# Performance work log

Hardware: AMD Instinct MI355X
Metric: run time of the kernel (lower is better)

## Reference

```python
"""Two layers of a hybrid decoder trunk with parallel gated token mixers.

Input  x: (BATCH, SEQ, D_MODEL) float32. Output: (BATCH, SEQ, D_MODEL).
Sixteen learned meta tokens are prepended. They sit at the end of a leading
partial block of length BLOCK, so the real tokens keep their block
boundaries. The meta tokens are dropped from the output. Each layer:
  h = RMSNorm_pre(x)
  one combined input projection -> [attn q,k,v,gate | ret q,k,v,gate |
                                    conv B,C,x,gate | 3 merge gates]
  A: sliding-window GQA (window 128) with per-head sinks + shared T5 bias
  B: multi-scale retention, chunkwise recurrent form
  C: short gated conv  B * conv3(C * x_in)
  each branch times SiLU(gate), projected to D_MODEL (stacked projection),
  merged by per-channel sigmoid gates, then one output projection
  x = x + RMSNorm_post(merged)
"""
import math
import jax, jax.numpy as jnp
from jax import lax
import numpy as np

D_MODEL = 1024
BATCH = 16
SEQ = 2048
DEPTH = 2

N_META = 16
BLOCK = 128
PAD_FRONT = BLOCK - N_META

ATT_HEADS = 8
ATT_KV_HEADS = 2
ATT_HEAD_DIM = 64
ATT_WIDTH = ATT_HEADS * ATT_HEAD_DIM
ATT_KV_WIDTH = ATT_KV_HEADS * ATT_HEAD_DIM
WINDOW = 128
N_BUCKETS = 32
MAX_EXACT = N_BUCKETS // 2
MAX_DISTANCE = 128

RET_HEADS = 4
RET_HEAD_DIM = 128
RET_WIDTH = RET_HEADS * RET_HEAD_DIM
ROT_BASE = 10000.0

CONV_WIDTH = 512
CONV_K = 3

N_BRANCH = 3
BRANCH_WIDTH = 512
SPLITS = (ATT_WIDTH, ATT_KV_WIDTH, ATT_KV_WIDTH, ATT_WIDTH,
          RET_WIDTH, RET_WIDTH, RET_WIDTH, RET_WIDTH,
          CONV_WIDTH, CONV_WIDTH, CONV_WIDTH, CONV_WIDTH,
          N_BRANCH * D_MODEL)
PROJ_WIDTH = 8448
RMS_EPS = 1e-6
GN_EPS = 1e-6
NEG_INF = -1e30


def _split_points():
    return [int(v) for v in np.cumsum(SPLITS)[:-1]]


def rms_norm(x, g):
    xf = x.astype(jnp.float32)
    y = xf * lax.rsqrt(jnp.mean(xf * xf, axis=-1, keepdims=True) + RMS_EPS)
    return (y * g.astype(jnp.float32)).astype(x.dtype)


def t5_causal_bucket(dist):
    n = jnp.maximum(dist, 0)
    nf = jnp.maximum(n, 1).astype(jnp.float32)
    large = MAX_EXACT + (jnp.log(nf / MAX_EXACT) / math.log(MAX_DISTANCE / MAX_EXACT)
                         * (N_BUCKETS - MAX_EXACT)).astype(jnp.int32)
    large = jnp.minimum(large, N_BUCKETS - 1)
    return jnp.where(n < MAX_EXACT, n, large)


def sliding_window_attention(q, k, v, sinks, rel_bias, valid):
    B, Lp = q.shape[0], q.shape[1]
    nc = Lp // BLOCK
    G = ATT_HEADS // ATT_KV_HEADS
    qb = q.reshape(B, nc, BLOCK, ATT_KV_HEADS, G, ATT_HEAD_DIM)

    def band(t):
        tb = t.reshape((B, nc, BLOCK) + t.shape[2:])
        prev = jnp.concatenate([jnp.zeros_like(tb[:, :1]), tb[:, :-1]], axis=1)
        return jnp.concatenate([prev, tb], axis=2)

    kb, vb = band(k), band(v)
    vblk = valid.reshape(nc, BLOCK)
    vprev = jnp.concatenate([jnp.zeros_like(vblk[:1]), vblk[:-1]], axis=0)
    valid_band = jnp.concatenate([vprev, vblk], axis=1)

    r = jnp.arange(BLOCK)[:, None]
    c = jnp.arange(2 * BLOCK)[None, :]
    dist = BLOCK + r - c
    in_window = (dist >= 0) & (dist < WINDOW)
    bias = rel_bias[t5_causal_bucket(dist)]
    bias = bias.reshape(BLOCK, 2 * BLOCK, ATT_KV_HEADS, G).transpose(2, 3, 0, 1).astype(jnp.float32)
    mask = in_window[None] & valid_band[:, None, :]

    s = jnp.einsum('bnqhgd,bnkhd->bnhgqk', qb, kb).astype(jnp.float32) * (ATT_HEAD_DIM ** -0.5) + bias
    s = jnp.where(mask[None, :, None, None], s, NEG_INF)
    sink = sinks.astype(jnp.float32).reshape(ATT_KV_HEADS, G)[None, None, :, :, None, None]
    m = jnp.maximum(jnp.max(s, axis=-1, keepdims=True), sink)
    p = jnp.exp(s - m)
    denom = jnp.sum(p, axis=-1, keepdims=True) + jnp.exp(sink - m)
    p = (p / denom).astype(v.dtype)
    o = jnp.einsum('bnhgqk,bnkhd->bnqhgd', p, vb)
    return o.reshape(B, Lp, ATT_WIDTH)


def rotate(t, pos):
    half = t.shape[-1] // 2
    theta = 1.0 / (ROT_BASE ** jnp.linspace(0.0, 1.0, half, dtype=jnp.float32))
    ang = pos.astype(jnp.float32)[:, None] * theta[None, :]
    cos = jnp.cos(ang)[None, :, None, :]
    sin = jnp.sin(ang)[None, :, None, :]
    t1, t2 = t[..., :half].astype(jnp.float32), t[..., half:].astype(jnp.float32)
    return jnp.concatenate([t1 * cos - t2 * sin, t1 * sin + t2 * cos], axis=-1).astype(t.dtype)


def retention(q, k, v, valid, pos):
    B, Lp = q.shape[0], q.shape[1]
    nc = Lp // BLOCK
    q = rotate(q, pos)
    k = rotate(k, pos) * (RET_HEAD_DIM ** -0.5)
    k = k * valid[None, :, None, None].astype(k.dtype)
    log_gamma = jnp.log1p(-(2.0 ** (-5.0 - jnp.arange(RET_HEADS, dtype=jnp.float32))))
    i = jnp.arange(BLOCK, dtype=jnp.float32)
    diff = i[:, None] - i[None, :]
    decay = jnp.where(diff[None] >= 0, jnp.exp(diff[None] * log_gamma[:, None, None]), 0.0)
    zeta = jnp.exp((BLOCK - 1 - i)[None, :] * log_gamma[:, None])
    xi = jnp.exp((i + 1)[None, :] * log_gamma[:, None])
    gamma_chunk = jnp.exp(BLOCK * log_gamma)[None, :, None, None]

    shp = (B, nc, BLOCK, RET_HEADS, RET_HEAD_DIM)
    qc, kc, vc = q.reshape(shp), k.reshape(shp), v.reshape(shp)
    inner_s = jnp.einsum('bnihd,bnjhd->bnhij', qc, kc) * decay
    inner = jnp.einsum('bnhij,bnjhe->bnihe', inner_s, vc)
    chunk_kv = jnp.einsum('bnjhd,bnjhe,hj->nbhde', kc, vc, zeta)

    def step(state, kv):
        return gamma_chunk * state + kv, state

    _, prev_states = lax.scan(step, jnp.zeros_like(chunk_kv[0]), chunk_kv)
    cross = jnp.einsum('bnihd,nbhde,hi->bnihe', qc, prev_states, xi)
    o = (inner + cross).astype(jnp.float32)
    mu = jnp.mean(o, axis=-1, keepdims=True)
    var = jnp.mean(jnp.square(o - mu), axis=-1, keepdims=True)
    o = (o - mu) * lax.rsqrt(var + GN_EPS)
    return o.reshape(B, Lp, RET_WIDTH).astype(q.dtype)


def short_conv_mixer(b_gate, c_gate, x_in, conv_w, valid):
    u = c_gate * x_in * valid[None, :, None].astype(x_in.dtype)
    y = lax.conv_general_dilated(u, conv_w[:, None, :].astype(u.dtype), window_strides=(1,),
                                 padding=[(CONV_K - 1, 0)],
                                 dimension_numbers=('NWC', 'WIO', 'NWC'),
                                 feature_group_count=CONV_WIDTH)
    return b_gate * y


def hybrid_layer(x, valid, pos, rel_bias, g_pre, w_in, conv_w, sinks, w_branch, w_out, g_post):
    B, Lp, _ = x.shape
    h = rms_norm(x, g_pre)
    proj = h @ w_in
    (aq, ak, av, ag, rq, rk, rv, rg, cb, cc, cx, cg, merge) = jnp.split(proj, _split_points(), axis=-1)

    ya = sliding_window_attention(aq.reshape(B, Lp, ATT_HEADS, ATT_HEAD_DIM),
                                  ak.reshape(B, Lp, ATT_KV_HEADS, ATT_HEAD_DIM),
                                  av.reshape(B, Lp, ATT_KV_HEADS, ATT_HEAD_DIM),
                                  sinks, rel_bias, valid) * jax.nn.silu(ag)
    yr = retention(rq.reshape(B, Lp, RET_HEADS, RET_HEAD_DIM),
                   rk.reshape(B, Lp, RET_HEADS, RET_HEAD_DIM),
                   rv.reshape(B, Lp, RET_HEADS, RET_HEAD_DIM), valid, pos) * jax.nn.silu(rg)
    yc = short_conv_mixer(cb, cc, cx, conv_w, valid) * jax.nn.silu(cg)

    branches = jnp.stack([ya, yr, yc], axis=2)
    branch_out = jnp.einsum('blgc,gcd->blgd', branches, w_branch)
    gates = jax.nn.sigmoid(merge.reshape(B, Lp, N_BRANCH, D_MODEL))
    mixed = jnp.sum(gates * branch_out, axis=2) @ w_out
    return x + rms_norm(mixed, g_post).astype(x.dtype)


def setup_inputs(seed: int = 0) -> dict:
    key = jax.random.key(seed)
    ks = jax.random.split(key, 10)
    f32 = jnp.float32
    x = jax.random.normal(ks[0], (BATCH, SEQ, D_MODEL), f32)
    meta_tokens = jax.random.normal(ks[1], (N_META, D_MODEL), f32)
    rel_bias = 0.1 * jax.random.normal(ks[2], (N_BUCKETS, ATT_HEADS), f32)
    norm_pre = 1.0 + 0.01 * jax.random.normal(ks[3], (DEPTH, D_MODEL), f32)
    w_in = jax.random.normal(ks[4], (DEPTH, D_MODEL, PROJ_WIDTH), f32) * (D_MODEL ** -0.5)
    conv_w = jax.random.normal(ks[5], (DEPTH, CONV_K, CONV_WIDTH), f32) * (CONV_K ** -0.5)
    attn_sinks = 0.5 * jax.random.normal(ks[6], (DEPTH, ATT_HEADS), f32)
    w_branch = jax.random.normal(ks[7], (DEPTH, N_BRANCH, BRANCH_WIDTH, D_MODEL), f32) * (BRANCH_WIDTH ** -0.5)
    w_out = jax.random.normal(ks[8], (DEPTH, D_MODEL, D_MODEL), f32) * (D_MODEL ** -0.5)
    norm_post = 1.0 + 0.01 * jax.random.normal(ks[9], (DEPTH, D_MODEL), f32)
    return {"x": x, "meta_tokens": meta_tokens, "rel_bias": rel_bias, "norm_pre": norm_pre,
            "w_in": w_in, "conv_w": conv_w, "attn_sinks": attn_sinks, "w_branch": w_branch,
            "w_out": w_out, "norm_post": norm_post}


def reference(x, meta_tokens, rel_bias, norm_pre, w_in, conv_w, attn_sinks, w_branch, w_out, norm_post):
    B, S, _ = x.shape
    pad = jnp.zeros((B, PAD_FRONT, D_MODEL), x.dtype)
    meta = jnp.broadcast_to(meta_tokens[None].astype(x.dtype), (B, N_META, D_MODEL))
    h = jnp.concatenate([pad, meta, x], axis=1)
    idx = jnp.arange(PAD_FRONT + N_META + S)
    valid = idx >= PAD_FRONT
    pos = idx - PAD_FRONT
    for l in range(DEPTH):
        h = hybrid_layer(h, valid, pos, rel_bias, norm_pre[l], w_in[l], conv_w[l],
                         attn_sinks[l], w_branch[l], w_out[l], norm_post[l])
    return h[:, PAD_FRONT + N_META:]
```

## Files before the change

### kernel.hip

```cpp
#include <hip/hip_runtime.h>
#include <cstdio>
#include <cstdint>
#include <cmath>
namespace pg8 {
#define PG8_LAS __attribute__((address_space(3)))
typedef unsigned short bf16_t;
typedef short bf16x8 __attribute__((ext_vector_type(8)));
typedef float f32x4 __attribute__((ext_vector_type(4)));
typedef unsigned u32x4 __attribute__((ext_vector_type(4)));
constexpr int BM = 256, BK = 64, HALF = 128, HTB = HALF * BK * 2  , STAGE_BYTES = 8 * HTB, NXCD = 8, WGM = 8;

__host__ __device__ __forceinline__ int lds_byte(int r, int c) { const int st = (r >> 4) * 2 + (c >> 5), rr = r & 15, cc = c & 31, ob = rr * 64 + cc * 2; return st * 1024 + (ob ^ (((ob >> 9) & 1) << 5)); }
__host__ __device__ __forceinline__ void stage_rc(int b, int& R, int& C) { const int st = b / 1024, sb = b % 1024, swz = sb ^ (((sb >> 9) & 1) << 5); R = (st >> 1) * 16 + swz / 64; C = (st & 1) * 32 + (swz % 64) / 2; }
__host__ __device__ __forceinline__ int perm32(int rho) { const int n = rho >> 4, i = rho & 15; return 8 * (i >> 2) + 4 * n + (i & 3); }

struct Unit { int pm, pn; };
struct Gemm { const bf16_t* A; const bf16_t* Bt; int M, N, K; };

struct StaticOrder {
    int nM, nN, nwg, G, c;
    __host__ __device__ void init(int M, int N, int G_, int c_) { nM = M / BM; nN = N / BM; nwg = nM * nN; G = G_; c = c_; }
    __host__ __device__ bool next(int i, Unit& u) const {
        const long L = (long)i * G + c; if (L >= nwg) return false;
        int wgid = (int)L; { const int q = nwg / NXCD, r = nwg % NXCD, xcd = wgid % NXCD, off = wgid / NXCD; wgid = (xcd < r ? xcd * (q + 1) : r * (q + 1) + (xcd - r) * q) + off; }
        const int nig = WGM * nN, gid = wgid / nig, fm = gid * WGM, gsz = (nM - fm) < WGM ? (nM - fm) : WGM;
        u.pm = fm + ((wgid % nig) % gsz); u.pn = (wgid % nig) / gsz; return true;
    }
    __device__ __forceinline__ void a_ready(const Unit&) const {}
    __device__ __forceinline__ void done(const Unit&) const {}
};


typedef __bf16 bf16x2n __attribute__((ext_vector_type(2))); typedef float f32x2n __attribute__((ext_vector_type(2)));
__device__ __forceinline__ unsigned cvt_pk_bf16(float lo, float hi) { const f32x2n v = {lo, hi}; return __builtin_bit_cast(unsigned, __builtin_convertvector(v, bf16x2n)); }
__device__ __forceinline__ float bflo(unsigned w) { return __uint_as_float(w << 16); }
__device__ __forceinline__ float bfhi(unsigned w) { return __uint_as_float(w & 0xffff0000u); }

struct EpiF32 {
    static constexpr bool PERM = false, AFTER_DRAIN = false, MID = false;
    float* C; int ldc;
    __device__ __forceinline__ void operator()(const f32x4 (&acc)[2][2][4][2], const Unit& u, int wr, int wc, int fr, int fq) const {
        const int row0 = u.pm * BM + wr * 64 + fr, col0 = u.pn * BM + wc * 32 + 4 * fq;
#pragma unroll
        for (int ai = 0; ai < 2; ++ai)
#pragma unroll
            for (int m = 0; m < 4; ++m) { float* rowp = C + (size_t)(row0 + ai * HALF + m * 16) * ldc + col0;
#pragma unroll
                for (int bj = 0; bj < 2; ++bj)
#pragma unroll
                    for (int n = 0; n < 2; ++n) *(f32x4*)(rowp + bj * HALF + n * 16) = acc[ai][bj][m][n]; }
    }
};
struct EpiBf16 {
    static constexpr bool PERM = true, AFTER_DRAIN = false, MID = false;
    bf16_t* O; int ldc;
    __device__ __forceinline__ void operator()(const f32x4 (&acc)[2][2][4][2], const Unit& u, int wr, int wc, int fr, int fq) const {
        const int row0 = u.pm * BM + wr * 64 + fr; const int col0 = u.pn * BM + wc * 32 + 8 * fq;
#pragma unroll
        for (int ai = 0; ai < 2; ++ai)
#pragma unroll
            for (int m = 0; m < 4; ++m) { bf16_t* rowp = O + (size_t)(row0 + ai * HALF + m * 16) * ldc + col0;
#pragma unroll
                for (int bj = 0; bj < 2; ++bj) { const f32x4 v0 = acc[ai][bj][m][0], v1 = acc[ai][bj][m][1];
                    u32x4 w; w.x = cvt_pk_bf16(v0[0], v0[1]); w.y = cvt_pk_bf16(v0[2], v0[3]); w.z = cvt_pk_bf16(v1[0], v1[1]); w.w = cvt_pk_bf16(v1[2], v1[3]);
                    *(u32x4*)(rowp + bj * HALF) = w; } }
    }
};
struct EpiGate {
    static constexpr bool PERM = true, AFTER_DRAIN = false, MID = true;
    static constexpr int LDG = 8448;
    bf16_t* O; int ldc; const bf16_t* G;
    __device__ __forceinline__ void scale(f32x4 (&acc)[2][2][4][2], const Unit& u, int which, int wr, int wc, int fr, int fq) const {
        unsigned off0 = ((unsigned)(u.pm * BM + wr * 64 + fr) * (unsigned)LDG + (unsigned)(u.pn * BM + wc * 32 + 8 * fq)) * 2u;
        asm volatile("" : "+v"(off0));
        const char* gb = (const char*)G + (size_t)((which == 3 ? 2 : which - 1) * 1024) * 2;
#pragma unroll
        for (int ai = 0; ai < 2; ++ai)
#pragma unroll
            for (int m = 0; m < 4; ++m) {
#pragma unroll
                for (int bj = 0; bj < 2; ++bj) {
                    const unsigned off = off0 + (unsigned)((ai * HALF + m * 16) * LDG * 2 + bj * HALF * 2);
                    const u32x4 wa = *(const u32x4*)(gb + off);
                    const u32x4 wb = *(const u32x4*)(gb + off + 2048);
                    float a[8] = {bflo(wa.x), bfhi(wa.x), bflo(wa.y), bfhi(wa.y), bflo(wa.z), bfhi(wa.z), bflo(wa.w), bfhi(wa.w)};
                    float b[8] = {bflo(wb.x), bfhi(wb.x), bflo(wb.y), bfhi(wb.y), bflo(wb.z), bfhi(wb.z), bflo(wb.w), bfhi(wb.w)};
                    float f[8];
#pragma unroll
                    for (int e = 0; e < 8; ++e) {
                        const float ea = __expf(-a[e]);
                        if (which == 3) f[e] = __builtin_amdgcn_rcpf(1.0f + ea);
                        else { const float eb = __expf(-b[e]); f[e] = (1.0f + eb) * __builtin_amdgcn_rcpf(1.0f + ea); }
                    }
                    f32x4 v0 = acc[ai][bj][m][0], v1 = acc[ai][bj][m][1];
                    v0[0] *= f[0]; v0[1] *= f[1]; v0[2] *= f[2]; v0[3] *= f[3]; v1[0] *= f[4]; v1[1] *= f[5]; v1[2] *= f[6]; v1[3] *= f[7];
                    acc[ai][bj][m][0] = v0; acc[ai][bj][m][1] = v1; }
                asm volatile("" ::: "memory"); }
    }
    __device__ __forceinline__ void mid(f32x4 (&acc)[2][2][4][2], const Unit& u, int which, int wr, int wc, int fr, int fq) const { scale(acc, u, which, wr, wc, fr, fq); }
    __device__ __forceinline__ void operator()(f32x4 (&acc)[2][2][4][2], const Unit& u, int wr, int wc, int fr, int fq) const {
        scale(acc, u, 3, wr, wc, fr, fq);
        const int row0 = u.pm * BM + wr * 64 + fr; const int col0 = u.pn * BM + wc * 32 + 8 * fq;
#pragma unroll
        for (int ai = 0; ai < 2; ++ai)
#pragma unroll
            for (int m = 0; m < 4; ++m) { bf16_t* rowp = O + (size_t)(row0 + ai * HALF + m * 16) * ldc + col0;
#pragma unroll
                for (int bj = 0; bj < 2; ++bj) { const f32x4 v0 = acc[ai][bj][m][0], v1 = acc[ai][bj][m][1];
                    u32x4 w; w.x = cvt_pk_bf16(v0[0], v0[1]); w.y = cvt_pk_bf16(v0[2], v0[3]); w.z = cvt_pk_bf16(v1[0], v1[1]); w.w = cvt_pk_bf16(v1[2], v1[3]);
                    *(u32x4*)(rowp + bj * HALF) = w; } }
    }
};
template <class Epi, class Sched, bool ALIGN_EPI = false, bool SP2 = false>
__device__ __forceinline__ void gemm_phase(PG8_LAS unsigned char* lds, const Gemm g, const Sched& S, const Epi& E, const int tid) {
    const int wid = __builtin_amdgcn_readfirstlane(tid >> 6), lane = tid & 63, wr = wid >> 2, wc = wid & 3, fr = lane & 15, fq = lane >> 4;
    const int K = g.K, nt = K / BK;
    unsigned voffA[2], voffB[2];
#pragma unroll
    for (int i = 0; i < 2; ++i) { int R, C; stage_rc(tid * 16 + i * 8192, R, C); const int Rb = Epi::PERM ? ((R & ~31) + perm32(R & 31)) : R;
        voffA[i] = (unsigned)(R * K + C) * 2u; voffB[i] = (unsigned)(Rb * K + C) * 2u; }
    const size_t kstep = (size_t)(BK * 2);
    const size_t hstep = (size_t)HALF * K * 2;
    const size_t tstep = 2 * hstep;
    const unsigned ldsw = (unsigned)wid * 1024u;
    const int aoff = lds_byte(wr * 64 + fr, fq * 8), boff = lds_byte(wc * 32 + fr, fq * 8);
#define PG8_SA(b, h) (((b) * 2 + (h)) * HTB)
#define PG8_SB(b, h) ((4 + (b) * 2 + (h)) * HTB)
#define PG8_STAGE(bufoff, gbase, voff) do { _Pragma("unroll") for (int _i = 0; _i < 2; ++_i) \
        __builtin_amdgcn_global_load_lds((const unsigned*)((const char*)(gbase) + (voff)[_i]), (PG8_LAS unsigned*)(lds + (bufoff) + ldsw + _i * 8192), 16, 0, 0); } while (0)
#define PG8_LDA(dst, b, h) do { _Pragma("unroll") for (int m = 0; m < 4; ++m) _Pragma("unroll") for (int k = 0; k < 2; ++k) dst[m][k] = *(const PG8_LAS bf16x8*)(lds + PG8_SA(b, h) + aoff + m * 2048 + k * 1024); } while (0)
#define PG8_LDB(dst, b, h) do { _Pragma("unroll") for (int n = 0; n < 2; ++n) _Pragma("unroll") for (int k = 0; k < 2; ++k) dst[n][k] = *(const PG8_LAS bf16x8*)(lds + PG8_SB(b, h) + boff + n * 2048 + k * 1024); } while (0)
#define PG8_MMA(ai, bj, At, Bt) do { __builtin_amdgcn_s_setprio(1); _Pragma("unroll") for (int m = 0; m < 4; ++m) _Pragma("unroll") for (int n = 0; n < 2; ++n) _Pragma("unroll") for (int k = 0; k < 2; ++k) \
        acc[ai][bj][m][n] = __builtin_amdgcn_mfma_f32_16x16x32_bf16(Bt[n][k], At[m][k], acc[ai][bj][m][n], 0, 0, 0); __builtin_amdgcn_s_setprio(0); } while (0)
#define PG8_WAIT_V(n) asm volatile("s_waitcnt vmcnt(" #n ")" ::: "memory")
#define PG8_WAIT_L(n) asm volatile("s_waitcnt lgkmcnt(" #n ")" ::: "memory")
#define PG8_BAR __builtin_amdgcn_s_barrier()
#define PG8_SCHED __builtin_amdgcn_sched_barrier(0)
    Unit cur, nxt; int ui = 0;
    if (!S.next(0, cur)) return;
    f32x4 acc[2][2][4][2];
#pragma unroll
    for (int a = 0; a < 2; ++a)
#pragma unroll
        for (int b = 0; b < 2; ++b)
#pragma unroll
            for (int m = 0; m < 4; ++m)
#pragma unroll
                for (int n = 0; n < 2; ++n) acc[a][b][m][n] = (f32x4){0.f, 0.f, 0.f, 0.f};
    bf16x8 At[4][2], B0[2][2], B1[2][2];
    const char* cA = (const char*)g.A + (size_t)cur.pm * tstep; const char* cB = (const char*)g.Bt + (size_t)cur.pn * tstep;
    S.a_ready(cur);
    if constexpr (SP2) {
        PG8_STAGE(PG8_SB(0, 0), cB, voffB); PG8_STAGE(PG8_SB(0, 1), cB + hstep, voffB); PG8_STAGE(PG8_SA(0, 0), cA, voffA); PG8_STAGE(PG8_SA(0, 1), cA + hstep, voffA);
        if (wr == 1) PG8_BAR;
        PG8_WAIT_V(2); PG8_BAR;
        PG8_STAGE(PG8_SB(1, 0), cB + kstep, voffB); PG8_STAGE(PG8_SA(1, 0), cA + kstep, voffA); PG8_STAGE(PG8_SB(1, 1), cB + hstep + kstep, voffB);
        PG8_WAIT_V(6); PG8_BAR;
    } else {
        PG8_STAGE(PG8_SB(0, 0), cB, voffB); PG8_STAGE(PG8_SA(0, 0), cA, voffA); PG8_STAGE(PG8_SB(0, 1), cB + hstep, voffB); PG8_STAGE(PG8_SA(0, 1), cA + hstep, voffA);
        if (wr == 1) PG8_BAR;
        PG8_WAIT_V(4); PG8_BAR;
        PG8_STAGE(PG8_SB(1, 0), cB + kstep, voffB); PG8_STAGE(PG8_SA(1, 0), cA + kstep, voffA); PG8_STAGE(PG8_SB(1, 1), cB + hstep + kstep, voffB);
        PG8_WAIT_V(6); PG8_BAR;
    }
    for (;;) {
        const bool has_next = S.next(ui + 1, nxt);
        const char* nA = has_next ? (const char*)g.A + (size_t)nxt.pm * tstep : cA; const char* nB = has_next ? (const char*)g.Bt + (size_t)nxt.pn * tstep : cB;
        const int seg = Epi::MID ? 8 : nt;
        for (int t0 = 0; t0 < nt; t0 += seg) {
        for (int t = t0; t < t0 + seg; t += 2) {
            const bool last = (t == nt - 2);
            const char* a1 = cA + (size_t)(t + 1) * kstep;
            const char* a2 = last ? nA : cA + (size_t)(t + 2) * kstep; const char* b2 = last ? nB : cB + (size_t)(t + 2) * kstep;
            const char* a3 = a2 + kstep; const char* b3 = b2 + kstep;
            if (last && has_next) S.a_ready(nxt);
            if constexpr (SP2) {
            PG8_LDB(B0, 0, 0); PG8_LDB(B1, 0, 1); PG8_SCHED; PG8_LDA(At, 0, 0); PG8_STAGE(PG8_SA(1, 1), a1 + hstep, voffA);
            PG8_WAIT_V(8); PG8_WAIT_L(0); PG8_BAR; PG8_MMA(0, 0, At, B0); PG8_MMA(0, 1, At, B1); PG8_BAR; PG8_SCHED;
            PG8_LDA(At, 0, 1); PG8_STAGE(PG8_SB(0, 0), b2, voffB); PG8_STAGE(PG8_SB(0, 1), b2 + hstep, voffB); PG8_STAGE(PG8_SA(0, 0), a2, voffA);
            PG8_WAIT_V(8); PG8_WAIT_L(0); PG8_BAR; PG8_MMA(1, 0, At, B0); PG8_MMA(1, 1, At, B1); PG8_BAR; PG8_SCHED;
            PG8_LDB(B0, 1, 0); PG8_LDB(B1, 1, 1); PG8_SCHED; PG8_LDA(At, 1, 0); PG8_STAGE(PG8_SA(0, 1), a2 + hstep, voffA);
            PG8_WAIT_V(8); PG8_WAIT_L(0); PG8_BAR; PG8_MMA(0, 0, At, B0); PG8_MMA(0, 1, At, B1); PG8_BAR; PG8_SCHED;
            PG8_LDA(At, 1, 1); PG8_STAGE(PG8_SB(1, 0), b3, voffB); PG8_STAGE(PG8_SB(1, 1), b3 + hstep, voffB); PG8_STAGE(PG8_SA(1, 0), a3, voffA);
            PG8_WAIT_V(8); PG8_WAIT_L(0); PG8_BAR; PG8_MMA(1, 0, At, B0); PG8_MMA(1, 1, At, B1); PG8_BAR; PG8_SCHED;
            } else {
            PG8_LDB(B0, 0, 0); PG8_SCHED; PG8_LDA(At, 0, 0); PG8_STAGE(PG8_SA(1, 1), a1 + hstep, voffA);
            PG8_WAIT_L(8); PG8_BAR; PG8_WAIT_L(0); PG8_MMA(0, 0, At, B0); PG8_BAR; PG8_SCHED;
            PG8_LDB(B1, 0, 1); PG8_STAGE(PG8_SB(0, 0), b2, voffB);
            PG8_BAR; PG8_WAIT_L(0); PG8_MMA(0, 1, At, B1); PG8_BAR;
            PG8_LDA(At, 0, 1); PG8_STAGE(PG8_SA(0, 0), a2, voffA);
            PG8_BAR; PG8_WAIT_L(0); PG8_MMA(1, 0, At, B0); PG8_BAR; PG8_SCHED;
            PG8_STAGE(PG8_SB(0, 1), b2 + hstep, voffB);
            PG8_WAIT_V(6); PG8_BAR; PG8_MMA(1, 1, At, B1); PG8_BAR;
            PG8_LDB(B0, 1, 0); PG8_SCHED; PG8_LDA(At, 1, 0); PG8_STAGE(PG8_SA(0, 1), a2 + hstep, voffA);
            PG8_WAIT_L(8); PG8_BAR; PG8_WAIT_L(0); PG8_MMA(0, 0, At, B0); PG8_BAR; PG8_SCHED;
            PG8_LDB(B1, 1, 1); PG8_STAGE(PG8_SB(1, 0), b3, voffB);
            PG8_BAR; PG8_WAIT_L(0); PG8_MMA(0, 1, At, B1); PG8_BAR;
            PG8_LDA(At, 1, 1); PG8_STAGE(PG8_SA(1, 0), a3, voffA);
            PG8_BAR; PG8_WAIT_L(0); PG8_MMA(1, 0, At, B0); PG8_BAR; PG8_SCHED;
            PG8_STAGE(PG8_SB(1, 1), b3 + hstep, voffB);
            PG8_WAIT_V(6); PG8_BAR; PG8_MMA(1, 1, At, B1); PG8_BAR;
            }
        }
        if constexpr (Epi::MID) { if (t0 + seg < nt) E.mid(acc, cur, t0 / seg + 1, wr, wc, fr, fq); }
        }
        if constexpr (ALIGN_EPI) { if (wr == 0) PG8_BAR; }
        if constexpr (!Epi::AFTER_DRAIN) { E(acc, cur, wr, wc, fr, fq); S.done(cur); }
        if (!has_next) break;
#pragma unroll
        for (int a = 0; a < 2; ++a)
#pragma unroll
            for (int b = 0; b < 2; ++b)
#pragma unroll
                for (int m = 0; m < 4; ++m)
#pragma unroll
                    for (int n = 0; n < 2; ++n) acc[a][b][m][n] = (f32x4){0.f, 0.f, 0.f, 0.f};
        cur = nxt; cA = nA; cB = nB; ++ui;
        if constexpr (ALIGN_EPI) { if (wr == 1) PG8_BAR; }
    }
    PG8_WAIT_V(0);
    if constexpr (!ALIGN_EPI) { if (wr == 0) PG8_BAR; }
    PG8_BAR;
    if constexpr (Epi::AFTER_DRAIN) { E.fused(acc, cur, wr, wc, fr, fq, lds, wid, lane); S.done(cur); }
#undef PG8_SA
#undef PG8_SB
#undef PG8_STAGE
#undef PG8_LDA
#undef PG8_LDB
#undef PG8_MMA
#undef PG8_WAIT_V
#undef PG8_WAIT_L
#undef PG8_BAR
#undef PG8_SCHED
}
}

constexpr int NWAVES = 8, NTHR = 512;
constexpr int D = 1024, BATCH = 16, SEQ = 2048, BLK = 128, NMETA = 16, PADF = 112, LP = 2176, NCH = 17;
constexpr int PW = 8448;
constexpr int HB = 8, MH = HB * LP;
constexpr int C_AQ = 0, C_AK = 512, C_AV = 640, C_AG = 768, C_RQ = 1280, C_RK = 1792, C_RV = 2304, C_RG = 2816, C_CB = 3328, C_CC = 3840, C_CX = 4352, C_CG = 4864, C_MG = 5376;
constexpr int BRW = 1536;
constexpr float RMS_EPS = 1e-6f, GN_EPS = 1e-6f;
constexpr int NPH = 6, NSTEPS = 1 + 4 * NPH;

constexpr size_t MiB = 1u << 20;
constexpr size_t WS_CTL = 0, CTL_ZERO_BYTES = 1 * MiB;
constexpr size_t WS_WIN = 1 * MiB, WIN_BYTES = (size_t)PW * D * 2;
constexpr size_t WS_WBR = 34 * MiB, WBR_BYTES = (size_t)D * BRW * 2;
constexpr size_t WS_WOUT = 40 * MiB, WOUT_BYTES = (size_t)D * D * 2;
constexpr size_t WS_ROT = 44 * MiB;
constexpr size_t WS_XN = 46 * MiB;
constexpr size_t WS_BR = 80 * MiB;
constexpr size_t WS_H = 131 * MiB;
constexpr size_t WS_PROJ = 199 * MiB;
constexpr size_t WS_KV = 480 * MiB;
constexpr size_t WS_END = 498 * MiB;
static_assert(WS_WIN + 2 * WIN_BYTES <= WS_WBR && WS_WBR + 2 * WBR_BYTES <= WS_WOUT && WS_WOUT + 2 * WOUT_BYTES <= WS_ROT && WS_ROT + (size_t)LP * 64 * 8 <= WS_XN, "ws map 1");
static_assert(WS_XN + (size_t)MH * D * 2 <= WS_BR && WS_BR + (size_t)MH * BRW * 2 <= WS_H && WS_H + (size_t)MH * D * 4 <= WS_PROJ && WS_PROJ + (size_t)MH * PW * 2 <= WS_KV && WS_KV + (size_t)HB * 4 * NCH * 128 * 128 * 2 <= WS_END, "ws map 2");
constexpr int CW_TMO = 0, CW_CODE = 1, CW_BAR = 4096;

constexpr int RING_OFF = 0, RING_BYTES = 131072;
constexpr int LDS_BYTES = 147456;
constexpr int LDSCTL_OFF = LDS_BYTES - 1024, MISC_OFF = LDSCTL_OFF + 320;

#define GAS __attribute__((address_space(1)))
#define LAS __attribute__((address_space(3)))
typedef unsigned short bf16;
typedef unsigned v4u __attribute__((ext_vector_type(4)));
typedef unsigned v2u __attribute__((ext_vector_type(2)));
typedef float f32x4 __attribute__((ext_vector_type(4)));
typedef GAS unsigned gu32;
#define RLX_AGENT __ATOMIC_RELAXED, __HIP_MEMORY_SCOPE_AGENT
#define LDS_WAIT() asm volatile("s_waitcnt lgkmcnt(0)" ::: "memory")
#define VM_WAIT() asm volatile("s_waitcnt vmcnt(0)" ::: "memory")
__device__ __forceinline__ unsigned f2bf(float f) { unsigned u = __builtin_bit_cast(unsigned, f); return (u + 0x7fffu + ((u >> 16) & 1u)) >> 16; }
__device__ __forceinline__ unsigned pk2(float lo, float hi) { return f2bf(lo) | (f2bf(hi) << 16); }
__device__ __forceinline__ float bf2f(bf16 h) { return __uint_as_float((unsigned)h << 16); }
__device__ __forceinline__ float bflo(unsigned w) { return __uint_as_float(w << 16); }
__device__ __forceinline__ float bfhi(unsigned w) { return __uint_as_float(w & 0xffff0000u); }
__device__ __forceinline__ v4u zero4() { unsigned z = 0u; asm volatile("" : "+v"(z)); return (v4u){z, z, z, z}; }
__device__ __forceinline__ float silu(float g) { return g / (1.0f + __expf(-g)); }
__device__ __forceinline__ float wave_sum(float v) {
#pragma unroll
    for (int o = 1; o < 64; o <<= 1) v += __shfl_xor(v, o);
    return v;
}
__device__ __forceinline__ float wave_max(float v) {
#pragma unroll
    for (int o = 1; o < 64; o <<= 1) v = fmaxf(v, __shfl_xor(v, o));
    return v;
}
__device__ __forceinline__ int t5_bucket(int n) {
    return n < 16 ? n : 16 + (n >= 19) + (n >= 21) + (n >= 24) + (n >= 27) + (n >= 31) + (n >= 35) + (n >= 40) + (n >= 46) + (n >= 52) + (n >= 59) + (n >= 67) + (n >= 77) + (n >= 87) + (n >= 99) + (n >= 113);
}

#define XB_TMO      128
#define XB_XCNT(j)  (256  + 64 * (j))
#define XB_XSUB(j)  (1280 + 64 * (j))
#define XB_XGEN(j)  (2304 + 64 * (j))
#define XB_TOP      3328
#define XB_TOPGEN   3392
#define XCD_BAR_WORDS 3456
#define XB_SPIN_CAP (1u << 18)

__device__ __forceinline__ unsigned xb_ld(unsigned* p)              { return __hip_atomic_load(p, __ATOMIC_RELAXED, __HIP_MEMORY_SCOPE_AGENT); }
__device__ __forceinline__ unsigned xb_add(unsigned* p, unsigned v) { return __hip_atomic_fetch_add(p, v, __ATOMIC_RELAXED, __HIP_MEMORY_SCOPE_AGENT); }
__device__ __forceinline__ unsigned xb_xcc_id() { return (unsigned)__builtin_amdgcn_s_getreg((3 << 11) | 20) & 0xFu; }
#define XB_SPIN(cond, bar) do { unsigned _sp = 0; while (cond) { __builtin_amdgcn_s_sleep(1); \
    if ((++_sp & 255u) == 0u) { if (xb_ld(&(bar)[XB_TMO])) break; if (_sp > XB_SPIN_CAP) { atomicAdd(&(bar)[XB_TMO], 1u); break; } } } } while (0)

struct XcdBarrier {
    unsigned* bar; unsigned x;
    volatile LAS unsigned* st;
};

__device__ __forceinline__ XcdBarrier xcd_barrier_post(unsigned* bar, volatile LAS unsigned* st) {
    XcdBarrier b; b.bar = bar; b.x = xb_xcc_id(); b.st = st;
    if (threadIdx.x == 0) (void)xb_add(&bar[XB_XCNT(b.x)], 1u);
    return b;
}
__device__ __forceinline__ void xcd_barrier_complete(unsigned* bar, unsigned x, unsigned& nloc, unsigned& nx) {
    const unsigned G = gridDim.x * gridDim.y * gridDim.z;
    unsigned sum, cnt, mine, sp = 0u;
    for (;;) {
        sum = 0u; cnt = 0u; mine = 0u;
#pragma unroll
        for (unsigned j = 0; j < 16; ++j) { const unsigned c = xb_ld(&bar[XB_XCNT(j)]); sum += c; cnt += (c > 0u) ? 1u : 0u; mine = (j == x) ? c : mine; }
        if (sum == G) break;
        __builtin_amdgcn_s_sleep(1);
        if ((++sp & 255u) == 0u) { if (xb_ld(&bar[XB_TMO])) break; if (sp > XB_SPIN_CAP) { atomicAdd(&bar[XB_TMO], 1u); break; } }
    }
    nloc = mine > 0u ? mine : 1u; nx = cnt > 0u ? cnt : 1u;
}

__device__ __forceinline__ void xcd_barrier(const XcdBarrier& b) {
    asm volatile("s_waitcnt vmcnt(0)" ::: "memory");
    __syncthreads();
    if (threadIdx.x == 0) {
        unsigned* bar = b.bar;
        __builtin_amdgcn_s_waitcnt(0);
        unsigned nloc = b.st[0], nx = b.st[1];
        if (nloc == 0u) { xcd_barrier_complete(bar, b.x, nloc, nx); b.st[0] = nloc; b.st[1] = nx; }
        const unsigned old = xb_add(&bar[XB_XSUB(b.x)], 1u);
        const unsigned gen = old / nloc;
        if (old + 1u == (gen + 1u) * nloc) {
            __builtin_amdgcn_fence(__ATOMIC_RELEASE, "agent");
            asm volatile("s_waitcnt vmcnt(0)" ::: "memory");
            const unsigned og = xb_add(&bar[XB_TOP], 1u);
            const unsigned tg = og / nx;
            if (og + 1u == (tg + 1u) * nx) xb_add(&bar[XB_TOPGEN], 1u);
            else XB_SPIN(xb_ld(&bar[XB_TOPGEN]) == tg, bar);
            __builtin_amdgcn_fence(__ATOMIC_ACQUIRE, "agent");
            xb_add(&bar[XB_XGEN(b.x)], 1u);
            asm volatile("s_waitcnt vmcnt(0)" ::: "memory");
        } else {
            XB_SPIN(xb_ld(&bar[XB_XGEN(b.x)]) == gen, bar);
            __builtin_amdgcn_fence(__ATOMIC_ACQUIRE, "agent");
            asm volatile("s_waitcnt vmcnt(0)" ::: "memory");
        }
    }
    __syncthreads();
}


struct Args { const float* in[10]; float* out; unsigned char* ws; int ph_lo, ph_hi; };

__device__ __forceinline__ void p0_transpose_item(const float* W, int K, int N, bf16* WT, int ldt, int koff, LAS float* scr, int item, int lane) {
    const int nblk = N / 32, kb = item / nblk, nb = item % nblk, k0 = 64 * kb, n0 = 32 * nb;
#pragma unroll 8
    for (int i = 0; i < 32; ++i) { const int kk = 2 * i + (lane >> 5); scr[kk * 33 + (lane & 31)] = W[(size_t)(k0 + kk) * N + n0 + (lane & 31)]; }
    LDS_WAIT(); asm volatile("" ::: "memory");
    const int c = lane & 7;
#pragma unroll
    for (int j = 0; j < 4; ++j) { const int n = (lane >> 3) + 8 * j; const LAS float* s = scr + (8 * c) * 33 + n;
        v4u o; o.x = pk2(s[0 * 33], s[1 * 33]); o.y = pk2(s[2 * 33], s[3 * 33]); o.z = pk2(s[4 * 33], s[5 * 33]); o.w = pk2(s[6 * 33], s[7 * 33]);
        *(GAS v4u*)(WT + (size_t)(n0 + n) * ldt + koff + k0 + 8 * c) = o; }
    LDS_WAIT(); asm volatile("" ::: "memory");
}

__device__ __forceinline__ void rms_row_to_bf16(const f32x4 (&v)[4], const float* g, bf16* orow, int lane) {
    float s2 = 0.f;
#pragma unroll
    for (int j = 0; j < 4; ++j) s2 += (v[j].x * v[j].x + v[j].y * v[j].y) + (v[j].z * v[j].z + v[j].w * v[j].w);
    const float rstd = 1.0f / sqrtf(wave_sum(s2) * (1.f / D) + RMS_EPS);
    GAS v2u* o8 = (GAS v2u*)orow + lane;
#pragma unroll
    for (int j = 0; j < 4; ++j) { const f32x4 gg = ((const f32x4*)g)[lane + 64 * j]; v2u w; w.x = pk2(v[j].x * rstd * gg.x, v[j].y * rstd * gg.y); w.y = pk2(v[j].z * rstd * gg.z, v[j].w * rstd * gg.w); o8[64 * j] = w; }
}
__device__ __forceinline__ void zero_row_bf16(bf16* orow, int lane) {
    GAS v2u* o8 = (GAS v2u*)orow + lane;
#pragma unroll
    for (int j = 0; j < 4; ++j) o8[64 * j] = (v2u){0u, 0u};
}
__device__ __forceinline__ void xn_from_input(const Args& a, int half, int gw, int NGW, int lane) {
    bf16* XN = (bf16*)(a.ws + WS_XN);
    for (int r = gw; r < MH; r += NGW) {
        const int bl = r / LP, idx = r - bl * LP, b = half * HB + bl;
        bf16* orow = XN + (size_t)r * D;
        if (idx < PADF) { zero_row_bf16(orow, lane); continue; }
        const float* src = idx < BLK ? a.in[1] + (size_t)(idx - PADF) * D : a.in[0] + ((size_t)b * SEQ + (idx - BLK)) * D;
        f32x4 v[4];
#pragma unroll
        for (int j = 0; j < 4; ++j) v[j] = ((const f32x4*)src)[lane + 64 * j];
        rms_row_to_bf16(v, a.in[3], orow, lane);
    }
}

__device__ __forceinline__ void p0_prologue(const Args& a, LAS unsigned char* lds, int tid, int wave, int lane) {
    LAS float* scr = (LAS float*)(lds + RING_OFF + wave * 16384);
    const int gw = blockIdx.x * NWAVES + wave, NGW = gridDim.x * NWAVES;
    constexpr int I_IN = (D / 64) * (PW / 32), I_BR = (512 / 64) * (D / 32), I_OUT = (D / 64) * (D / 32);
    constexpr int PER_LAYER = I_IN + 3 * I_BR + I_OUT, NITEMS = 2 * PER_LAYER;
    for (int it = gw; it < NITEMS; it += NGW) {
        const int l = it / PER_LAYER; int r = it - l * PER_LAYER;
        if (r < I_IN) { p0_transpose_item(a.in[4] + (size_t)l * D * PW, D, PW, (bf16*)(a.ws + WS_WIN + l * WIN_BYTES), D, 0, scr, r, lane); continue; } r -= I_IN;
        if (r < 3 * I_BR) { const int g = r / I_BR; p0_transpose_item(a.in[7] + ((size_t)l * 3 + g) * 512 * D, 512, D, (bf16*)(a.ws + WS_WBR + l * WBR_BYTES), BRW, g * 512, scr, r - g * I_BR, lane); continue; } r -= 3 * I_BR;
        p0_transpose_item(a.in[8] + (size_t)l * D * D, D, D, (bf16*)(a.ws + WS_WOUT + l * WOUT_BYTES), D, 0, scr, r, lane);
    }
    float* rc = (float*)(a.ws + WS_ROT); float* rs = rc + LP * 64;
    for (int e = (blockIdx.x * NTHR + tid); e < LP * 64; e += gridDim.x * NTHR) {
        const int idx = e >> 6, i = e & 63;
        const float lin = (float)i / 63.0f;
        const float theta = (float)(1.0 / pow(10000.0, (double)lin));
        const float ang = (float)(idx - PADF) * theta;
        rc[e] = (float)cos((double)ang); rs[e] = (float)sin((double)ang);
    }
    xn_from_input(a, 0, gw, NGW, lane);
}

__device__ __forceinline__ void p5_norm_residual(const Args& a, int half, int layer, int gw, int NGW, int lane) {
    const float* Y = (const float*)(a.ws + WS_PROJ); float* H = (float*)(a.ws + WS_H); bf16* XN = (bf16*)(a.ws + WS_XN);
    const float* gpost = a.in[9] + layer * D;
    for (int r = gw; r < MH; r += NGW) {
        const int bl = r / LP, idx = r - bl * LP, b = half * HB + bl;
        if (idx < PADF) {
            if (layer == 0) { zero_row_bf16(XN + (size_t)r * D, lane);
#pragma unroll
                for (int j = 0; j < 4; ++j) ((v4u*)(H + (size_t)r * D))[lane + 64 * j] = zero4(); }
            continue;
        }
        if (layer == 1 && idx < BLK) continue;
        f32x4 y[4], h[4]; float s2 = 0.f;
        const float* hsrc = layer == 0 ? (idx < BLK ? a.in[1] + (size_t)(idx - PADF) * D : a.in[0] + ((size_t)b * SEQ + (idx - BLK)) * D) : H + (size_t)r * D;
#pragma unroll
        for (int j = 0; j < 4; ++j) { y[j] = ((const f32x4*)(Y + (size_t)r * D))[lane + 64 * j]; h[j] = ((const f32x4*)hsrc)[lane + 64 * j]; s2 += (y[j].x * y[j].x + y[j].y * y[j].y) + (y[j].z * y[j].z + y[j].w * y[j].w); }
        const float rstd = 1.0f / sqrtf(wave_sum(s2) * (1.f / D) + RMS_EPS);
#pragma unroll
        for (int j = 0; j < 4; ++j) { const f32x4 gg = ((const f32x4*)gpost)[lane + 64 * j];
            h[j].x += y[j].x * rstd * gg.x; h[j].y += y[j].y * rstd * gg.y; h[j].z += y[j].z * rstd * gg.z; h[j].w += y[j].w * rstd * gg.w; }
        if (layer == 0) {
#pragma unroll
            for (int j = 0; j < 4; ++j) ((f32x4*)(H + (size_t)r * D))[lane + 64 * j] = h[j];
            rms_row_to_bf16(h, a.in[3] + D, XN + (size_t)r * D, lane);
        } else {
            float* orow = a.out + ((size_t)b * SEQ + (idx - BLK)) * D;
#pragma unroll
            for (int j = 0; j < 4; ++j) ((f32x4*)orow)[lane + 64 * j] = h[j];
        }
    }
}

__device__ __forceinline__ void attn_simple(const Args& a, int layer, int wave, int lane) {
    const bf16* PROJ = (const bf16*)(a.ws + WS_PROJ); bf16* BR = (bf16*)(a.ws + WS_BR);
    const float* rel_bias = a.in[2]; const float* sinks = a.in[6] + layer * 8;
    const int gw = blockIdx.x * NWAVES + wave, NGW = gridDim.x * NWAVES;
    for (int task = gw; task < MH * 8; task += NGW) {
        const int r = task >> 3, hq = task & 7, hk = hq >> 2;
        const int idx = r % LP;
        bf16* op = BR + (size_t)r * BRW + hq * 64 + lane;
        if (idx < PADF) { *op = 0; continue; }
        const bf16* prow = PROJ + (size_t)r * PW;
        float q[64];
#pragma unroll
        for (int c = 0; c < 8; ++c) { const v4u w = ((const v4u*)(prow + C_AQ + hq * 64))[c];
            q[8 * c + 0] = bflo(w.x); q[8 * c + 1] = bfhi(w.x); q[8 * c + 2] = bflo(w.y); q[8 * c + 3] = bfhi(w.y); q[8 * c + 4] = bflo(w.z); q[8 * c + 5] = bfhi(w.z); q[8 * c + 6] = bflo(w.w); q[8 * c + 7] = bfhi(w.w); }
        float s[2];
#pragma unroll
        for (int t = 0; t < 2; ++t) {
            const int dist = t * 64 + lane; float acc = 0.f;
            if (idx - dist >= PADF) {
                const v4u* kp = (const v4u*)(PROJ + (size_t)(r - dist) * PW + C_AK + hk * 64);
#pragma unroll
                for (int c = 0; c < 8; ++c) { const v4u w = kp[c];
                    acc += q[8 * c + 0] * bflo(w.x) + q[8 * c + 1] * bfhi(w.x) + q[8 * c + 2] * bflo(w.y) + q[8 * c + 3] * bfhi(w.y) + q[8 * c + 4] * bflo(w.z) + q[8 * c + 5] * bfhi(w.z) + q[8 * c + 6] * bflo(w.w) + q[8 * c + 7] * bfhi(w.w); }
                s[t] = acc * 0.125f + rel_bias[t5_bucket(dist) * 8 + hq];
            } else s[t] = -1e30f;
        }
        const float sink = sinks[hq];
        const float m = fmaxf(wave_max(fmaxf(s[0], s[1])), sink);
        const float e0 = __expf(s[0] - m), e1 = __expf(s[1] - m);
        const float denom = wave_sum(e0 + e1) + __expf(sink - m);
        const float p0 = e0 / denom, p1 = e1 / denom;
        float o = 0.f;
        for (int dist = 0; dist < 128; ++dist) {
            const float pj = __shfl(dist < 64 ? p0 : p1, dist & 63);
            if (idx - dist >= PADF) o += pj * bf2f(PROJ[(size_t)(r - dist) * PW + C_AV + hk * 64 + lane]);
        }
        const float g = bf2f(prow[C_AG + hq * 64 + lane]);
        *op = (bf16)f2bf(o * silu(g));
    }
}
__device__ __forceinline__ void conv_simple(const Args& a, int layer, int tid) {
    const bf16* PROJ = (const bf16*)(a.ws + WS_PROJ); bf16* BR = (bf16*)(a.ws + WS_BR);
    const float* cw = a.in[5] + layer * 3 * 512;
    for (int i = blockIdx.x * NTHR + tid; i < MH * 512; i += gridDim.x * NTHR) {
        const int r = i >> 9, c = i & 511, idx = r % LP;
        bf16* op = BR + (size_t)r * BRW + 1024 + c;
        if (idx < PADF) { *op = 0; continue; }
        const bf16* p = PROJ + (size_t)r * PW + c;
        const float u0 = bf2f(p[C_CC]) * bf2f(p[C_CX]);
        const float u1 = idx - 1 >= PADF ? bf2f(p[C_CC - PW]) * bf2f(p[C_CX - PW]) : 0.f;
        const float u2 = idx - 2 >= PADF ? bf2f(p[C_CC - 2 * PW]) * bf2f(p[C_CX - 2 * PW]) : 0.f;
        const float y = cw[2 * 512 + c] * u0 + cw[512 + c] * u1 + cw[c] * u2;
        *op = (bf16)f2bf(bf2f(p[C_CB]) * y * silu(bf2f(p[C_CG])));
    }
}
__device__ __forceinline__ void ret_simple(const Args& a, int unit, LAS unsigned char* lds, int tid, int wave, int lane) {
    const bf16* PROJ = (const bf16*)(a.ws + WS_PROJ); bf16* BR = (bf16*)(a.ws + WS_BR);
    const float* rc = (const float*)(a.ws + WS_ROT); const float* rs = rc + LP * 64;
    LAS float* qs = (LAS float*)lds; LAS float* ks = qs + 128; LAS float* vs = ks + 128; LAS float* red = vs + 128; LAS float* stat = red + 512;
    const int bl = unit >> 2, h = unit & 3, e = tid & 127, dg = tid >> 7;
    const float gamma = 1.0f - exp2f(-5.0f - (float)h);
    float S[32];
#pragma unroll
    for (int i = 0; i < 32; ++i) S[i] = 0.f;
    if (tid < 128) for (int idx = 0; idx < PADF; ++idx) BR[(size_t)(bl * LP + idx) * BRW + 512 + h * 128 + tid] = 0;
    for (int idx = PADF; idx < LP; ++idx) {
        const int r = bl * LP + idx; const bf16* prow = PROJ + (size_t)r * PW;
        if (tid < 384) {
            const int which = tid >> 7, d = tid & 127;
            if (which == 2) vs[d] = bf2f(prow[C_RV + h * 128 + d]);
            else { const int base = (which == 0 ? C_RQ : C_RK) + h * 128, i = d & 63; const float c = rc[idx * 64 + i], s = rs[idx * 64 + i];
                const float t1 = bf2f(prow[base + i]), t2 = bf2f(prow[base + 64 + i]);
                float val = d < 64 ? t1 * c - t2 * s : t1 * s + t2 * c;
                if (which == 1) { val *= 0.08838834764831845f; ks[d] = val; } else qs[d] = val; }
        }
        __syncthreads();
        float part = 0.f; const float ve = vs[e];
#pragma unroll
        for (int i = 0; i < 32; ++i) { S[i] = gamma * S[i] + ks[dg * 32 + i] * ve; part += qs[dg * 32 + i] * S[i]; }
        red[dg * 128 + e] = part;
        __syncthreads();
        float o = 0.f, dv = 0.f;
        if (tid < 128) { o = (red[e] + red[128 + e]) + (red[256 + e] + red[384 + e]); const float ws_ = wave_sum(o); if (lane == 0) stat[wave] = ws_; }
        __syncthreads();
        if (tid < 128) { const float mu = (stat[0] + stat[1]) * (1.f / 128.f); dv = o - mu; const float wq = wave_sum(dv * dv); if (lane == 0) stat[2 + wave] = wq; }
        __syncthreads();
        if (tid < 128) { const float var = (stat[2] + stat[3]) * (1.f / 128.f); const float on = dv / sqrtf(var + GN_EPS);
            BR[(size_t)r * BRW + 512 + h * 128 + e] = (bf16)f2bf(on * silu(bf2f(prow[C_RG + h * 128 + e]))); }
    }
    __syncthreads();
}


typedef float f32x16 __attribute__((ext_vector_type(16)));
typedef short bf16x8 __attribute__((ext_vector_type(8)));
#define MFMA32(a, b, c) __builtin_amdgcn_mfma_f32_32x32x16_bf16((a), (b), (c), 0, 0, 0)
__device__ __forceinline__ unsigned cvtpk(float lo, float hi) { return pg8::cvt_pk_bf16(lo, hi); }
__device__ __forceinline__ bf16x8 pack8(float a0, float a1, float a2, float a3, float a4, float a5, float a6, float a7) {
    v4u w; w.x = cvtpk(a0, a1); w.y = cvtpk(a2, a3); w.z = cvtpk(a4, a5); w.w = cvtpk(a6, a7); return __builtin_bit_cast(bf16x8, w);
}
__device__ __forceinline__ bf16x8 join2(v2u lo, v2u hi) { v4u w; w.x = lo.x; w.y = lo.y; w.z = hi.x; w.w = hi.y; return __builtin_bit_cast(bf16x8, w); }

constexpr int AT_KP = 144, AT_VP = 520;
constexpr int AT_K_OFF = 0, AT_VT_OFF = 256 * AT_KP, AT_BIAS_OFF = AT_VT_OFF + 64 * AT_VP, AT_END = AT_BIAS_OFF + 4 * 128 * 4;
__device__ __forceinline__ void attn_unit(const Args& a, int layer, int unit, LAS unsigned char* lds, int tid) {
    const bf16* PROJ = (const bf16*)(a.ws + WS_PROJ); bf16* BR = (bf16*)(a.ws + WS_BR);
    const int lane = tid & 63, wave = __builtin_amdgcn_readfirstlane(tid >> 6);
    const int bl = unit / (NCH * 2), rem = unit - bl * (NCH * 2), n = rem >> 1, hk = rem & 1;
    const int row_c0 = bl * LP + n * BLK;
#pragma unroll
    for (int k4 = 0; k4 < 4; ++k4) {
        const int it = tid + k4 * NTHR, c = it >> 3, ch = it & 7; v4u v = zero4();
        if (n > 0 || c >= BLK) v = *(const v4u*)(PROJ + (size_t)(row_c0 - BLK + c) * PW + C_AK + hk * 64 + ch * 8);
        *(LAS v4u*)(lds + AT_K_OFF + c * AT_KP + ch * 16) = v;
    }
#pragma unroll
    for (int k2 = 0; k2 < 2; ++k2) {
        const int it = tid + k2 * NTHR, ch = it >> 7, i = it & 127, c0 = 2 * i; v4u v0 = zero4(), v1 = v0;
        if (n > 0 || c0 >= BLK) { const bf16* p = PROJ + (size_t)(row_c0 - BLK + c0) * PW + C_AV + hk * 64 + ch * 8; v0 = *(const v4u*)p; v1 = *(const v4u*)(p + PW); }
        const unsigned e0[4] = {v0.x, v0.y, v0.z, v0.w}, e1[4] = {v1.x, v1.y, v1.z, v1.w};
#pragma unroll
        for (int k = 0; k < 4; ++k) {
            const unsigned lo = (e0[k] & 0xffffu) | (e1[k] << 16), hi = (e0[k] >> 16) | (e1[k] & 0xffff0000u);
            *(LAS unsigned*)(lds + AT_VT_OFF + (ch * 8 + 2 * k) * AT_VP + c0 * 2) = lo;
            *(LAS unsigned*)(lds + AT_VT_OFF + (ch * 8 + 2 * k + 1) * AT_VP + c0 * 2) = hi;
        }
    }
    { const int g = tid >> 7, dist = tid & 127; ((LAS float*)(lds + AT_BIAS_OFF))[tid] = a.in[2][t5_bucket(dist) * 8 + hk * 4 + g]; }
    __syncthreads();
    const int g = wave & 3, qh = wave >> 2, hq = hk * 4 + g, q = lane & 31, h = lane >> 5;
    const float sink = a.in[6][layer * 8 + hq];
    const LAS float* biasd = (const LAS float*)(lds + AT_BIAS_OFF) + g * 128;
    for (int qb2 = 0; qb2 < 2; ++qb2) {
        const int r0 = 64 * qh + 32 * qb2;
        const size_t grow = (size_t)(row_c0 + r0 + q);
        bf16x8 qf[4];
#pragma unroll
        for (int ks = 0; ks < 4; ++ks) qf[ks] = *(const bf16x8*)(PROJ + grow * PW + C_AQ + hq * 64 + 16 * ks + 8 * h);
        f32x16 sc[5];
#pragma unroll
        for (int t = 0; t < 5; ++t) {
            f32x16 acc;
#pragma unroll
            for (int i = 0; i < 16; ++i) acc[i] = 0.f;
#pragma unroll
            for (int ks = 0; ks < 4; ++ks) { const bf16x8 kf = *(const LAS bf16x8*)(lds + AT_K_OFF + (r0 + 32 * t + q) * AT_KP + (16 * ks + 8 * h) * 2); acc = MFMA32(kf, qf[ks], acc); }
            sc[t] = acc;
        }
        float mloc = -1e30f;
#pragma unroll
        for (int t = 0; t < 5; ++t)
#pragma unroll
            for (int reg = 0; reg < 16; ++reg) {
                const int kk = (reg & 3) + 8 * (reg >> 2) + 4 * h, dist = 128 + q - 32 * t - kk, kidx = (n - 1) * BLK + r0 + 32 * t + kk;
                const bool ok = (dist >= 0) && (dist < 128) && (kidx >= PADF);
                const float s = ok ? sc[t][reg] * 0.125f + biasd[dist & 127] : -1e30f;
                sc[t][reg] = s; mloc = fmaxf(mloc, s);
            }
        const float m = fmaxf(fmaxf(mloc, __shfl_xor(mloc, 32)), sink);
        float lloc = 0.f;
#pragma unroll
        for (int t = 0; t < 5; ++t)
#pragma unroll
            for (int reg = 0; reg < 16; ++reg) { const float p = __expf(sc[t][reg] - m); sc[t][reg] = p; lloc += p; }
        const float inv = 1.0f / (lloc + __shfl_xor(lloc, 32) + __expf(sink - m));
        f32x16 o[2];
#pragma unroll
        for (int db = 0; db < 2; ++db)
#pragma unroll
            for (int i = 0; i < 16; ++i) o[db][i] = 0.f;
#pragma unroll
        for (int t = 0; t < 5; ++t)
#pragma unroll
            for (int s2 = 0; s2 < 2; ++s2) {
                const bf16x8 pf = pack8(sc[t][8 * s2 + 0], sc[t][8 * s2 + 1], sc[t][8 * s2 + 2], sc[t][8 * s2 + 3], sc[t][8 * s2 + 4], sc[t][8 * s2 + 5], sc[t][8 * s2 + 6], sc[t][8 * s2 + 7]);
                const int keyb = r0 + 32 * t + 16 * s2 + 4 * h;
#pragma unroll
                for (int db = 0; db < 2; ++db) {
                    const LAS unsigned char* vp = lds + AT_VT_OFF + (32 * db + q) * AT_VP + keyb * 2;
                    const bf16x8 vf = join2(*(const LAS v2u*)vp, *(const LAS v2u*)(vp + 16));
                    o[db] = MFMA32(vf, pf, o[db]);
                }
            }
        const bf16* grp = PROJ + grow * PW + C_AG + hq * 64; bf16* orp = BR + grow * BRW + hq * 64;
#pragma unroll
        for (int db = 0; db < 2; ++db)
#pragma unroll
            for (int g4 = 0; g4 < 4; ++g4) {
                const int d0 = 32 * db + 8 * g4 + 4 * h;
                const v2u gw = *(const v2u*)(grp + d0);
                v2u w; w.x = cvtpk(o[db][4 * g4 + 0] * inv * silu(bflo(gw.x)), o[db][4 * g4 + 1] * inv * silu(bfhi(gw.x)));
                w.y = cvtpk(o[db][4 * g4 + 2] * inv * silu(bflo(gw.y)), o[db][4 * g4 + 3] * inv * silu(bfhi(gw.y)));
                *(v2u*)(orp + d0) = w;
            }
    }
    __syncthreads();
}

constexpr int CV_RUN = 8;
__device__ __forceinline__ void conv_item(const Args& a, int layer, int item, int lane) {
    const bf16* PROJ = (const bf16*)(a.ws + WS_PROJ); bf16* BR = (bf16*)(a.ws + WS_BR);
    const float* cw = a.in[5] + layer * 3 * 512 + lane * 8;
    float w0[8], w1[8], w2[8];
#pragma unroll
    for (int e = 0; e < 8; ++e) { w0[e] = cw[e]; w1[e] = cw[512 + e]; w2[e] = cw[1024 + e]; }
    const int rbeg = item * CV_RUN;
    const int idx0 = rbeg % LP;
    float u1[8], u2[8];
#pragma unroll
    for (int e = 0; e < 8; ++e) { u1[e] = 0.f; u2[e] = 0.f; }
    if (idx0 - 1 >= PADF) {
#pragma unroll
        for (int k = 2; k >= 1; --k) {
            const bf16* p = PROJ + (size_t)(rbeg - k) * PW + lane * 8;
            const v4u c = *(const v4u*)(p + C_CC), x = *(const v4u*)(p + C_CX);
            const unsigned cc[4] = {c.x, c.y, c.z, c.w}, xx[4] = {x.x, x.y, x.z, x.w};
#pragma unroll
            for (int e = 0; e < 4; ++e) { const float ua = bflo(cc[e]) * bflo(xx[e]), ub = bfhi(cc[e]) * bfhi(xx[e]); if (k == 2) { u2[2 * e] = ua; u2[2 * e + 1] = ub; } else { u1[2 * e] = ua; u1[2 * e + 1] = ub; } }
        }
    }
    for (int k = 0; k < CV_RUN; ++k) {
        const int r = rbeg + k, idx = idx0 + k;
        v4u outw = zero4();
        if (idx >= PADF) {
            const bf16* p = PROJ + (size_t)r * PW + lane * 8;
            const v4u c = *(const v4u*)(p + C_CC), x = *(const v4u*)(p + C_CX), b = *(const v4u*)(p + C_CB), gt = *(const v4u*)(p + C_CG);
            const unsigned cc[4] = {c.x, c.y, c.z, c.w}, xx[4] = {x.x, x.y, x.z, x.w}, bb[4] = {b.x, b.y, b.z, b.w}, gg[4] = {gt.x, gt.y, gt.z, gt.w};
            unsigned ow[4];
#pragma unroll
            for (int e = 0; e < 4; ++e) {
                const float ua = bflo(cc[e]) * bflo(xx[e]), ub = bfhi(cc[e]) * bfhi(xx[e]);
                const float ya = w2[2 * e] * ua + w1[2 * e] * u1[2 * e] + w0[2 * e] * u2[2 * e], yb = w2[2 * e + 1] * ub + w1[2 * e + 1] * u1[2 * e + 1] + w0[2 * e + 1] * u2[2 * e + 1];
                u2[2 * e] = u1[2 * e]; u2[2 * e + 1] = u1[2 * e + 1]; u1[2 * e] = ua; u1[2 * e + 1] = ub;
                ow[e] = cvtpk(bflo(bb[e]) * ya * silu(bflo(gg[e])), bfhi(bb[e]) * yb * silu(bfhi(gg[e])));
            }
            outw = (v4u){ow[0], ow[1], ow[2], ow[3]};
        }
        *(v4u*)(BR + (size_t)r * BRW + 1024 + lane * 8) = outw;
    }
}

constexpr int RT_P = 272;
constexpr int RT_KP = 0, RT_VT = 128 * RT_P, RT_KZT = 2 * 128 * RT_P, RT_ST = 2 * 128 * RT_P, RT_STAT = 3 * 128 * RT_P, RT_END = RT_STAT + 2 * 128 * 8;
constexpr int KV_IMG = 128 * 128;

template <bool W_KP, bool W_KZT>
__device__ __forceinline__ void ret_stage_k(const bf16* PROJ, const float* rc, const float* rs, LAS unsigned char* lds, int row0, int n, int hd, float l2g, int wave, int lane) {
    const int c = wave, jp = lane, j0 = 2 * jp;
    const bf16* p = PROJ + (size_t)(row0 + j0) * PW + C_RK + hd * 128 + c * 8;
    const v4u a0 = *(const v4u*)p, a1 = *(const v4u*)(p + 64), b0 = *(const v4u*)(p + PW), b1 = *(const v4u*)(p + PW + 64);
    const int idx0 = n * BLK + j0;
    const f32x4 ca0 = *(const f32x4*)(rc + idx0 * 64 + c * 8), ca1 = *(const f32x4*)(rc + idx0 * 64 + c * 8 + 4), sa0 = *(const f32x4*)(rs + idx0 * 64 + c * 8), sa1 = *(const f32x4*)(rs + idx0 * 64 + c * 8 + 4);
    const f32x4 cb0 = *(const f32x4*)(rc + (idx0 + 1) * 64 + c * 8), cb1 = *(const f32x4*)(rc + (idx0 + 1) * 64 + c * 8 + 4), sb0 = *(const f32x4*)(rs + (idx0 + 1) * 64 + c * 8), sb1 = *(const f32x4*)(rs + (idx0 + 1) * 64 + c * 8 + 4);
    const unsigned A0[4] = {a0.x, a0.y, a0.z, a0.w}, A1[4] = {a1.x, a1.y, a1.z, a1.w}, B0[4] = {b0.x, b0.y, b0.z, b0.w}, B1[4] = {b1.x, b1.y, b1.z, b1.w};
    const float CA[8] = {ca0.x, ca0.y, ca0.z, ca0.w, ca1.x, ca1.y, ca1.z, ca1.w}, SA[8] = {sa0.x, sa0.y, sa0.z, sa0.w, sa1.x, sa1.y, sa1.z, sa1.w};
    const float CB[8] = {cb0.x, cb0.y, cb0.z, cb0.w, cb1.x, cb1.y, cb1.z, cb1.w}, SB[8] = {sb0.x, sb0.y, sb0.z, sb0.w, sb1.x, sb1.y, sb1.z, sb1.w};
    const float ksc = 0.08838834764831845f;
    float ra1[8], ra2[8], rb1[8], rb2[8];
#pragma unroll
    for (int e = 0; e < 8; ++e) {
        const float t1a = (e & 1) ? bfhi(A0[e >> 1]) : bflo(A0[e >> 1]), t2a = (e & 1) ? bfhi(A1[e >> 1]) : bflo(A1[e >> 1]);
        const float t1b = (e & 1) ? bfhi(B0[e >> 1]) : bflo(B0[e >> 1]), t2b = (e & 1) ? bfhi(B1[e >> 1]) : bflo(B1[e >> 1]);
        ra1[e] = (t1a * CA[e] - t2a * SA[e]) * ksc; ra2[e] = (t1a * SA[e] + t2a * CA[e]) * ksc;
        rb1[e] = (t1b * CB[e] - t2b * SB[e]) * ksc; rb2[e] = (t1b * SB[e] + t2b * CB[e]) * ksc;
    }
    if (W_KP) {
        v4u w;
        w.x = cvtpk(ra1[0], ra1[1]); w.y = cvtpk(ra1[2], ra1[3]); w.z = cvtpk(ra1[4], ra1[5]); w.w = cvtpk(ra1[6], ra1[7]); *(LAS v4u*)(lds + RT_KP + j0 * RT_P + (c * 8) * 2) = w;
        w.x = cvtpk(ra2[0], ra2[1]); w.y = cvtpk(ra2[2], ra2[3]); w.z = cvtpk(ra2[4], ra2[5]); w.w = cvtpk(ra2[6], ra2[7]); *(LAS v4u*)(lds + RT_KP + j0 * RT_P + (64 + c * 8) * 2) = w;
        w.x = cvtpk(rb1[0], rb1[1]); w.y = cvtpk(rb1[2], rb1[3]); w.z = cvtpk(rb1[4], rb1[5]); w.w = cvtpk(rb1[6], rb1[7]); *(LAS v4u*)(lds + RT_KP + (j0 + 1) * RT_P + (c * 8) * 2) = w;
        w.x = cvtpk(rb2[0], rb2[1]); w.y = cvtpk(rb2[2], rb2[3]); w.z = cvtpk(rb2[4], rb2[5]); w.w = cvtpk(rb2[6], rb2[7]); *(LAS v4u*)(lds + RT_KP + (j0 + 1) * RT_P + (64 + c * 8) * 2) = w;
    }
    if (W_KZT) {
        const float za = exp2f((float)(127 - j0) * l2g), zb = exp2f((float)(126 - j0) * l2g);
#pragma unroll
        for (int e = 0; e < 8; ++e) {
            *(LAS unsigned*)(lds + RT_KZT + (c * 8 + e) * RT_P + j0 * 2) = cvtpk(ra1[e] * za, rb1[e] * zb);
            *(LAS unsigned*)(lds + RT_KZT + (64 + c * 8 + e) * RT_P + j0 * 2) = cvtpk(ra2[e] * za, rb2[e] * zb);
        }
    }
}
__device__ __forceinline__ void ret_stage_vt(const bf16* PROJ, LAS unsigned char* lds, int row0, int hd, int wave, int lane) {
#pragma unroll
    for (int cc = 0; cc < 2; ++cc) {
        const int c = wave + 8 * cc, j0 = 2 * lane;
        const bf16* p = PROJ + (size_t)(row0 + j0) * PW + C_RV + hd * 128 + c * 8;
        const v4u v0 = *(const v4u*)p, v1 = *(const v4u*)(p + PW);
        const unsigned e0[4] = {v0.x, v0.y, v0.z, v0.w}, e1[4] = {v1.x, v1.y, v1.z, v1.w};
#pragma unroll
        for (int k = 0; k < 4; ++k) {
            *(LAS unsigned*)(lds + RT_VT + (c * 8 + 2 * k) * RT_P + j0 * 2) = (e0[k] & 0xffffu) | (e1[k] << 16);
            *(LAS unsigned*)(lds + RT_VT + (c * 8 + 2 * k + 1) * RT_P + j0 * 2) = (e0[k] >> 16) | (e1[k] & 0xffff0000u);
        }
    }
}
__device__ __forceinline__ void ret_kv_unit(const Args& a, bf16* kvbase, int unit, LAS unsigned char* lds, int tid) {
    const bf16* PROJ = (const bf16*)(a.ws + WS_PROJ);
    const float* rc = (const float*)(a.ws + WS_ROT); const float* rs = rc + LP * 64;
    const int lane = tid & 63, wave = __builtin_amdgcn_readfirstlane(tid >> 6);
    const int bh = unit / NCH, n = unit - bh * NCH, bl = bh >> 2, hd = bh & 3;
    const float l2g = log2f(1.0f - exp2f(-5.0f - (float)hd));
    const int it = wave & 3, eh = wave >> 2, q = lane & 31, h = lane >> 5;
    const int row0 = bl * LP + n * BLK;
    ret_stage_k<false, true>(PROJ, rc, rs, lds, row0, n, hd, l2g, wave, lane);
    ret_stage_vt(PROJ, lds, row0, hd, wave, lane);
    __syncthreads();
    bf16* img = kvbase + (size_t)unit * KV_IMG;
#pragma unroll
    for (int eb = 0; eb < 2; ++eb) {
        const int et = 2 * eh + eb;
        f32x16 acc;
#pragma unroll
        for (int i = 0; i < 16; ++i) acc[i] = 0.f;
#pragma unroll
        for (int s8 = 0; s8 < 8; ++s8) {
            const bf16x8 kz = *(const LAS bf16x8*)(lds + RT_KZT + (32 * it + q) * RT_P + (16 * s8 + 8 * h) * 2);
            const bf16x8 vf = *(const LAS bf16x8*)(lds + RT_VT + (32 * et + q) * RT_P + (16 * s8 + 8 * h) * 2);
            acc = MFMA32(kz, vf, acc);
        }
        v4u w0, w1;
        w0.x = cvtpk(acc[0], acc[1]); w0.y = cvtpk(acc[2], acc[3]); w0.z = cvtpk(acc[4], acc[5]); w0.w = cvtpk(acc[6], acc[7]);
        w1.x = cvtpk(acc[8], acc[9]); w1.y = cvtpk(acc[10], acc[11]); w1.z = cvtpk(acc[12], acc[13]); w1.w = cvtpk(acc[14], acc[15]);
        v4u* op = (v4u*)(img + ((wave * 2 + eb) * 64 + lane) * 16);
        op[0] = w0; op[1] = w1;
    }
    __syncthreads();
}
__device__ __forceinline__ void ret_out_unit(const Args& a, const bf16* kvbase, int unit, LAS unsigned char* lds, int tid) {
    const bf16* PROJ = (const bf16*)(a.ws + WS_PROJ); bf16* BR = (bf16*)(a.ws + WS_BR);
    const float* rc = (const float*)(a.ws + WS_ROT); const float* rs = rc + LP * 64;
    const int lane = tid & 63, wave = __builtin_amdgcn_readfirstlane(tid >> 6);
    const int bh = unit / NCH, n = unit - bh * NCH, bl = bh >> 2, hd = bh & 3;
    const float l2g = log2f(1.0f - exp2f(-5.0f - (float)hd));
    const int it = wave & 3, eh = wave >> 2, q = lane & 31, h = lane >> 5;
    const int row0 = bl * LP + n * BLK;
    {
        f32x16 Sacc[2];
#pragma unroll
        for (int b = 0; b < 2; ++b)
#pragma unroll
            for (int i = 0; i < 16; ++i) Sacc[b][i] = 0.f;
        const bf16* img0 = kvbase + (size_t)(bh * NCH) * KV_IMG + (wave * 2 * 64 + lane) * 16;
        for (int m = 0; m < n; ++m) {
            const float w = exp2f(128.0f * (float)(n - 1 - m) * l2g);
            const v4u* ip = (const v4u*)(img0 + (size_t)m * KV_IMG);
            const v4u x0 = ip[0], x1 = ip[1], y0 = ip[64 * 2], y1 = ip[64 * 2 + 1];
            const unsigned X[8] = {x0.x, x0.y, x0.z, x0.w, x1.x, x1.y, x1.z, x1.w}, Y[8] = {y0.x, y0.y, y0.z, y0.w, y1.x, y1.y, y1.z, y1.w};
#pragma unroll
            for (int k = 0; k < 8; ++k) { Sacc[0][2 * k] += w * bflo(X[k]); Sacc[0][2 * k + 1] += w * bfhi(X[k]); Sacc[1][2 * k] += w * bflo(Y[k]); Sacc[1][2 * k + 1] += w * bfhi(Y[k]); }
        }
#pragma unroll
        for (int eb = 0; eb < 2; ++eb)
#pragma unroll
            for (int g4 = 0; g4 < 4; ++g4) {
                v2u w; w.x = cvtpk(Sacc[eb][4 * g4 + 0], Sacc[eb][4 * g4 + 1]); w.y = cvtpk(Sacc[eb][4 * g4 + 2], Sacc[eb][4 * g4 + 3]);
                *(LAS v2u*)(lds + RT_ST + (32 * (2 * eh + eb) + q) * RT_P + (32 * it + 8 * g4 + 4 * h) * 2) = w;
            }
    }
    ret_stage_k<true, false>(PROJ, rc, rs, lds, row0, n, hd, l2g, wave, lane);
    ret_stage_vt(PROJ, lds, row0, hd, wave, lane);
    bf16x8 qf[8];
    {
        const int il = 32 * it + q, idx = n * BLK + il;
        const bf16* p = PROJ + (size_t)(row0 + il) * PW + C_RQ + hd * 128;
#pragma unroll
        for (int ks = 0; ks < 4; ++ks) {
            const int d0 = 16 * ks + 8 * h;
            const v4u x1 = *(const v4u*)(p + d0), x2 = *(const v4u*)(p + 64 + d0);
            const f32x4 c0 = *(const f32x4*)(rc + idx * 64 + d0), c1 = *(const f32x4*)(rc + idx * 64 + d0 + 4), s0 = *(const f32x4*)(rs + idx * 64 + d0), s1 = *(const f32x4*)(rs + idx * 64 + d0 + 4);
            const unsigned X1[4] = {x1.x, x1.y, x1.z, x1.w}, X2[4] = {x2.x, x2.y, x2.z, x2.w};
            const float C[8] = {c0.x, c0.y, c0.z, c0.w, c1.x, c1.y, c1.z, c1.w}, S[8] = {s0.x, s0.y, s0.z, s0.w, s1.x, s1.y, s1.z, s1.w};
            float r1[8], r2[8];
#pragma unroll
            for (int e = 0; e < 8; ++e) { const float t1 = (e & 1) ? bfhi(X1[e >> 1]) : bflo(X1[e >> 1]), t2 = (e & 1) ? bfhi(X2[e >> 1]) : bflo(X2[e >> 1]); r1[e] = t1 * C[e] - t2 * S[e]; r2[e] = t1 * S[e] + t2 * C[e]; }
            qf[ks] = pack8(r1[0], r1[1], r1[2], r1[3], r1[4], r1[5], r1[6], r1[7]);
            qf[ks + 4] = pack8(r2[0], r2[1], r2[2], r2[3], r2[4], r2[5], r2[6], r2[7]);
        }
    }
    __syncthreads();
    bf16x8 tf[4][2];
#pragma unroll
    for (int jt = 0; jt < 4; ++jt) {
        if (jt <= it) {
            f32x16 acc;
#pragma unroll
            for (int i = 0; i < 16; ++i) acc[i] = 0.f;
#pragma unroll
            for (int ks = 0; ks < 8; ++ks) { const bf16x8 kf = *(const LAS bf16x8*)(lds + RT_KP + (32 * jt + q) * RT_P + (16 * ks + 8 * h) * 2); acc = MFMA32(kf, qf[ks], acc); }
#pragma unroll
            for (int reg = 0; reg < 16; ++reg) {
                const int diff = (32 * it + q) - (32 * jt + (reg & 3) + 8 * (reg >> 2) + 4 * h);
                acc[reg] = diff >= 0 ? acc[reg] * exp2f((float)diff * l2g) : 0.f;
            }
            tf[jt][0] = pack8(acc[0], acc[1], acc[2], acc[3], acc[4], acc[5], acc[6], acc[7]);
            tf[jt][1] = pack8(acc[8], acc[9], acc[10], acc[11], acc[12], acc[13], acc[14], acc[15]);
        }
    }
    const float xi = exp2f((float)(32 * it + q + 1) * l2g);
    f32x16 o[2];
#pragma unroll
    for (int eb = 0; eb < 2; ++eb) {
        const int et = 2 * eh + eb;
        f32x16 ain, ac;
#pragma unroll
        for (int i = 0; i < 16; ++i) { ain[i] = 0.f; ac[i] = 0.f; }
#pragma unroll
        for (int jt = 0; jt < 4; ++jt) {
            if (jt <= it) {
#pragma unroll
                for (int s2 = 0; s2 < 2; ++s2) {
                    const LAS unsigned char* vp = lds + RT_VT + (32 * et + q) * RT_P + (32 * jt + 16 * s2 + 4 * h) * 2;
                    ain = MFMA32(join2(*(const LAS v2u*)vp, *(const LAS v2u*)(vp + 16)), tf[jt][s2], ain);
                }
            }
        }
#pragma unroll
        for (int ks = 0; ks < 8; ++ks) { const bf16x8 sf = *(const LAS bf16x8*)(lds + RT_ST + (32 * et + q) * RT_P + (16 * ks + 8 * h) * 2); ac = MFMA32(sf, qf[ks], ac); }
#pragma unroll
        for (int i = 0; i < 16; ++i) o[eb][i] = ain[i] + xi * ac[i];
    }
    float sm = 0.f;
#pragma unroll
    for (int eb = 0; eb < 2; ++eb)
#pragma unroll
        for (int i = 0; i < 16; ++i) sm += o[eb][i];
    sm += __shfl_xor(sm, 32);
    const float mw = sm * (1.0f / 64.0f);
    float m2 = 0.f;
#pragma unroll
    for (int eb = 0; eb < 2; ++eb)
#pragma unroll
        for (int i = 0; i < 16; ++i) { const float dlt = o[eb][i] - mw; m2 += dlt * dlt; }
    m2 += __shfl_xor(m2, 32);
    if (h == 0) { LAS float* st = (LAS float*)(lds + RT_STAT) + (eh * 128 + 32 * it + q) * 2; st[0] = mw; st[1] = m2; }
    __syncthreads();
    {
        const LAS float* s0 = (const LAS float*)(lds + RT_STAT) + (0 * 128 + 32 * it + q) * 2; const LAS float* s1 = (const LAS float*)(lds + RT_STAT) + (1 * 128 + 32 * it + q) * 2;
        const float m0 = s0[0], q0 = s0[1], m1 = s1[0], q1 = s1[1];
        const float mean = 0.5f * (m0 + m1), dm = m0 - m1;
        const float var = (q0 + q1 + 32.0f * dm * dm) * (1.0f / 128.0f);
        const float rstd = 1.0f / sqrtf(var + GN_EPS);
        const size_t grow = (size_t)(row0 + 32 * it + q);
        const bf16* grp = PROJ + grow * PW + C_RG + hd * 128; bf16* orp = BR + grow * BRW + 512 + hd * 128;
#pragma unroll
        for (int eb = 0; eb < 2; ++eb)
#pragma unroll
            for (int g4 = 0; g4 < 4; ++g4) {
                const int e0 = 32 * (2 * eh + eb) + 8 * g4 + 4 * h;
                const v2u gw = *(const v2u*)(grp + e0);
                v2u w; w.x = cvtpk((o[eb][4 * g4 + 0] - mean) * rstd * silu(bflo(gw.x)), (o[eb][4 * g4 + 1] - mean) * rstd * silu(bfhi(gw.x)));
                w.y = cvtpk((o[eb][4 * g4 + 2] - mean) * rstd * silu(bflo(gw.y)), (o[eb][4 * g4 + 3] - mean) * rstd * silu(bfhi(gw.y)));
                *(v2u*)(orp + e0) = w;
            }
    }
    __syncthreads();
}
static_assert(AT_END <= LDSCTL_OFF && RT_END <= LDSCTL_OFF, "mixer LDS images fit below the control words");

#ifndef PROBE_RET
#define PROBE_RET 1
#endif
#ifndef PROBE_ATT
#define PROBE_ATT 1
#endif
#ifndef PROBE_CONV
#define PROBE_CONV 1
#endif
#ifndef PROBE_REP
#define PROBE_REP -1
#endif
#ifndef MIX_SIMPLE
#define MIX_SIMPLE 0
#endif
#ifndef MK_PER_STEP
#define MK_PER_STEP 0
#endif
__device__ __forceinline__ void run_step(const Args& args, int s, LAS unsigned char* lds, int tid, int bid, int G) {
    const int lane = tid & 63, wave = __builtin_amdgcn_readfirstlane(tid >> 6);
    const int gw = bid * NWAVES + wave, NGW = G * NWAVES;
    if (s == 0) {
        p0_prologue(args, lds, tid, wave, lane);
    } else {
        const int q = s - 1, hl = q / NPH, ph = q - hl * NPH, half = hl >> 1, layer = hl & 1;
        bf16* kvb = (bf16*)(args.ws + WS_KV);
        if (ph == 0) {
            pg8::Gemm g{(const pg8::bf16_t*)(args.ws + WS_XN), (const pg8::bf16_t*)(args.ws + WS_WIN + layer * WIN_BYTES), MH, PW, D};
            pg8::StaticOrder S; S.init(MH, PW, G, bid);
            pg8::EpiBf16 E{(pg8::bf16_t*)(args.ws + WS_PROJ), PW};
            pg8::gemm_phase<pg8::EpiBf16, pg8::StaticOrder, true, true>(lds + RING_OFF, g, S, E, tid);
        } else if (ph == 1) {
            const int NATT = HB * NCH * 2, NKV = HB * 4 * NCH;
            for (int rep = 0; rep < PROBE_ATT; ++rep) for (int u = bid; u < NATT; u += G) attn_unit(args, layer, u, lds, tid);
            for (int rep = 0; rep < PROBE_RET; ++rep) for (int u = G - 1 - bid; u < NKV; u += G) ret_kv_unit(args, kvb, u, lds, tid);
            for (int rep = 0; rep < PROBE_CONV; ++rep) for (int it = gw; it < MH / CV_RUN; it += NGW) conv_item(args, layer, it, lane);
        } else if (ph == 2) {
            const int NKV = HB * 4 * NCH;
            for (int rep = 0; rep < PROBE_RET; ++rep) for (int j = bid; j < NKV; j += G) { const int n = NCH - 1 - j / (HB * 4), bh = j % (HB * 4); ret_out_unit(args, kvb, bh * NCH + n, lds, tid); }
        } else if (ph == 3) {
            pg8::Gemm g{(const pg8::bf16_t*)(args.ws + WS_BR), (const pg8::bf16_t*)(args.ws + WS_WBR + layer * WBR_BYTES), MH, D, BRW};
            pg8::StaticOrder S; S.init(MH, D, G, bid);
            pg8::EpiGate E{(pg8::bf16_t*)(args.ws + WS_XN), D, (const pg8::bf16_t*)(args.ws + WS_PROJ) + C_MG};
            pg8::gemm_phase<pg8::EpiGate, pg8::StaticOrder, true, true>(lds + RING_OFF, g, S, E, tid);
        } else if (ph == 4) {
            pg8::Gemm g{(const pg8::bf16_t*)(args.ws + WS_XN), (const pg8::bf16_t*)(args.ws + WS_WOUT + layer * WOUT_BYTES), MH, D, D};
            pg8::StaticOrder S; S.init(MH, D, G, bid);
            pg8::EpiF32 E{(float*)(args.ws + WS_PROJ), D};
            pg8::gemm_phase<pg8::EpiF32, pg8::StaticOrder, true, true>(lds + RING_OFF, g, S, E, tid);
        } else {
            p5_norm_residual(args, half, layer, gw, NGW, lane);
            if (half == 0 && layer == 1) xn_from_input(args, 1, gw, NGW, lane);
        }
    }
}
typedef const __attribute__((address_space(4))) Args* KArgsPtr;
#if defined(__HIP_DEVICE_COMPILE__)
#define LOAD_ARGS(a) KArgsPtr a##_p = (KArgsPtr)__builtin_amdgcn_kernarg_segment_ptr(); asm volatile("" : "+s"(a##_p)); Args a; \
    _Pragma("unroll") for (int _i = 0; _i < 10; ++_i) a.in[_i] = a##_p->in[_i]; a.out = a##_p->out; a.ws = a##_p->ws; a.ph_lo = a##_p->ph_lo; a.ph_hi = a##_p->ph_hi
#else
#define LOAD_ARGS(a) const Args a = args
#endif

__global__ void __launch_bounds__(NTHR, 2) fwd_kernel(Args args) {
    extern __shared__ __attribute__((aligned(16))) unsigned char lds_raw[];
    LAS unsigned char* lds = (LAS unsigned char*)lds_raw;
    for (int u = threadIdx.x; u < (LDS_BYTES - LDSCTL_OFF) / 4; u += NTHR) ((LAS unsigned*)(lds + LDSCTL_OFF))[u] = 0u;
    __syncthreads();
    const int lo = args.ph_lo, hi = args.ph_hi;
#if MK_PER_STEP
    run_step(args, lo, lds, (int)threadIdx.x, (int)blockIdx.x, (int)gridDim.x);
#else
    (void)xcd_barrier_post((unsigned*)((gu32*)(args.ws + WS_CTL) + CW_BAR), (volatile LAS unsigned*)(lds + MISC_OFF) + 8);
#define GRID_BARRIER() do { LOAD_ARGS(b); XcdBarrier bar; bar.bar = (unsigned*)((gu32*)(b.ws + WS_CTL) + CW_BAR); bar.x = xb_xcc_id(); bar.st = (volatile LAS unsigned*)(lds + MISC_OFF) + 8; xcd_barrier(bar); } while (0)
    int s0 = lo;
    const int wave_s = __builtin_amdgcn_readfirstlane((int)threadIdx.x >> 6);
    if (s0 == 0) {
        { LOAD_ARGS(a); run_step(a, 0, lds, (int)threadIdx.x, (int)blockIdx.x, (int)gridDim.x); }
        if (hi > 1) GRID_BARRIER();
        s0 = 1;
    }
    for (int s = s0; s < hi; ++s) {
        LAS unsigned char* ldsq = lds; asm volatile("" : "+s"(ldsq));
        int bid = blockIdx.x, gsz = gridDim.x; asm volatile("" : "+s"(bid), "+s"(gsz));
        int tid; asm volatile("v_mbcnt_lo_u32_b32 %0, -1, 0\n\tv_mbcnt_hi_u32_b32 %0, -1, %0\n\tv_lshl_add_u32 %0, %1, 6, %0" : "=&v"(tid) : "s"(wave_s));
        int sq = s; asm volatile("" : "+s"(sq));
        if (sq == 0) continue;
        { LOAD_ARGS(a); run_step(a, sq, ldsq, tid, bid, gsz); }
#if PROBE_REP >= 0
        if ((sq - 1) % NPH == PROBE_REP) { GRID_BARRIER(); LOAD_ARGS(a); run_step(a, sq, ldsq, tid, bid, gsz); }
#endif
        if (s + 1 < hi) GRID_BARRIER();
    }
#endif
}

extern "C" void kernel_launch(void* const* d_in, const int* in_sizes, int n_in, void* d_out, int out_size, void* d_ws, size_t ws_size, hipStream_t stream) {
    static int grid = 0;
    if (grid == 0) {
        if (n_in != 10 || in_sizes[0] != BATCH * SEQ * D || out_size != BATCH * SEQ * D || ws_size < WS_END) { fprintf(stderr, "kernel_launch: unexpected shapes (n_in %d in0 %d out %d ws %zu)\n", n_in, n_in > 0 ? in_sizes[0] : -1, out_size, ws_size); grid = -1; return; }
        int dev = 0, cus = 0;
        if (hipGetDevice(&dev) != hipSuccess || hipDeviceGetAttribute(&cus, hipDeviceAttributeMultiprocessorCount, dev) != hipSuccess) { grid = -1; return; }
        if (hipFuncSetAttribute((const void*)fwd_kernel, hipFuncAttributeMaxDynamicSharedMemorySize, LDS_BYTES) != hipSuccess) { fprintf(stderr, "kernel_launch: hipFuncSetAttribute failed\n"); grid = -1; return; }
        (void)hipGetLastError();
        grid = cus;
    }
    if (grid < 0) return;
    if (hipMemsetAsync((char*)d_ws + WS_CTL, 0, CTL_ZERO_BYTES, stream) != hipSuccess) return;
    Args a{};
    for (int i = 0; i < 10; ++i) a.in[i] = (const float*)d_in[i];
    a.out = (float*)d_out; a.ws = (unsigned char*)d_ws;
#if MK_PER_STEP
    for (int s = 0; s < NSTEPS; ++s) { a.ph_lo = s; a.ph_hi = s + 1; hipLaunchKernelGGL(fwd_kernel, dim3(grid), dim3(NTHR), LDS_BYTES, stream, a); }
#else
    a.ph_lo = 0; a.ph_hi = NSTEPS; hipLaunchKernelGGL(fwd_kernel, dim3(grid), dim3(NTHR), LDS_BYTES, stream, a);
#endif
}
```

Before: 3.042 ms.

## Drop padded front block from GEMM rows; handle meta tokens in a side path

```diff
diff --git a/kernel.hip b/kernel.hip
--- a/kernel.hip
+++ b/kernel.hip
@@ -235,10 +235,11 @@
 }
 }
 
+
 constexpr int NWAVES = 8, NTHR = 512;
-constexpr int D = 1024, BATCH = 16, SEQ = 2048, BLK = 128, NMETA = 16, PADF = 112, LP = 2176, NCH = 17;
+constexpr int D = 1024, BATCH = 16, SEQ = 2048, BLK = 128, NMETA = 16, PADF = 112, LP = 2176;
 constexpr int PW = 8448;
-constexpr int HB = 8, MH = HB * LP;
+constexpr int HB = 8, MH = HB * SEQ, NCB = SEQ / BLK;
 constexpr int C_AQ = 0, C_AK = 512, C_AV = 640, C_AG = 768, C_RQ = 1280, C_RK = 1792, C_RV = 2304, C_RG = 2816, C_CB = 3328, C_CC = 3840, C_CX = 4352, C_CG = 4864, C_MG = 5376;
 constexpr int BRW = 1536;
 constexpr float RMS_EPS = 1e-6f, GN_EPS = 1e-6f;
@@ -251,13 +252,17 @@
 constexpr size_t WS_WOUT = 40 * MiB, WOUT_BYTES = (size_t)D * D * 2;
 constexpr size_t WS_ROT = 44 * MiB;
 constexpr size_t WS_XN = 46 * MiB;
-constexpr size_t WS_BR = 80 * MiB;
-constexpr size_t WS_H = 131 * MiB;
-constexpr size_t WS_PROJ = 199 * MiB;
-constexpr size_t WS_KV = 480 * MiB;
-constexpr size_t WS_END = 498 * MiB;
+constexpr size_t WS_BR = 78 * MiB;
+constexpr size_t WS_H = 126 * MiB;
+constexpr size_t WS_PROJ = 190 * MiB;
+constexpr size_t WS_KV = 454 * MiB;
+constexpr size_t WS_PROJM = 470 * MiB;
+constexpr size_t WS_BRM = 473 * MiB;
+constexpr size_t WS_MIXM = 474 * MiB, WS_YM = WS_MIXM + 64 * 1024, WS_XNM = WS_YM + 64 * 1024, WS_KVM = WS_XNM + 64 * 1024;
+constexpr size_t WS_END = 476 * MiB;
 static_assert(WS_WIN + 2 * WIN_BYTES <= WS_WBR && WS_WBR + 2 * WBR_BYTES <= WS_WOUT && WS_WOUT + 2 * WOUT_BYTES <= WS_ROT && WS_ROT + (size_t)LP * 64 * 8 <= WS_XN, "ws map 1");
-static_assert(WS_XN + (size_t)MH * D * 2 <= WS_BR && WS_BR + (size_t)MH * BRW * 2 <= WS_H && WS_H + (size_t)MH * D * 4 <= WS_PROJ && WS_PROJ + (size_t)MH * PW * 2 <= WS_KV && WS_KV + (size_t)HB * 4 * NCH * 128 * 128 * 2 <= WS_END, "ws map 2");
+static_assert(WS_XN + (size_t)MH * D * 2 <= WS_BR && WS_BR + (size_t)MH * BRW * 2 <= WS_H && WS_H + (size_t)MH * D * 4 <= WS_PROJ && WS_PROJ + (size_t)MH * PW * 2 <= WS_KV && WS_KV + (size_t)HB * 4 * NCB * 32768 <= WS_PROJM, "ws map 2");
+static_assert(WS_PROJM + (size_t)128 * PW * 2 <= WS_BRM && WS_BRM + (size_t)128 * BRW * 2 <= WS_MIXM && WS_KVM + 4 * 32768 <= WS_END, "ws map 3");
 constexpr int CW_TMO = 0, CW_CODE = 1, CW_BAR = 4096;
 
 constexpr int RING_OFF = 0, RING_BYTES = 131072;
@@ -284,11 +289,6 @@
 __device__ __forceinline__ float wave_sum(float v) {
 #pragma unroll
     for (int o = 1; o < 64; o <<= 1) v += __shfl_xor(v, o);
-    return v;
-}
-__device__ __forceinline__ float wave_max(float v) {
-#pragma unroll
-    for (int o = 1; o < 64; o <<= 1) v = fmaxf(v, __shfl_xor(v, o));
     return v;
 }
 __device__ __forceinline__ int t5_bucket(int n) {
@@ -388,18 +388,11 @@
 #pragma unroll
     for (int j = 0; j < 4; ++j) { const f32x4 gg = ((const f32x4*)g)[lane + 64 * j]; v2u w; w.x = pk2(v[j].x * rstd * gg.x, v[j].y * rstd * gg.y); w.y = pk2(v[j].z * rstd * gg.z, v[j].w * rstd * gg.w); o8[64 * j] = w; }
 }
-__device__ __forceinline__ void zero_row_bf16(bf16* orow, int lane) {
-    GAS v2u* o8 = (GAS v2u*)orow + lane;
-#pragma unroll
-    for (int j = 0; j < 4; ++j) o8[64 * j] = (v2u){0u, 0u};
-}
 __device__ __forceinline__ void xn_from_input(const Args& a, int half, int gw, int NGW, int lane) {
     bf16* XN = (bf16*)(a.ws + WS_XN);
-    for (int r = gw; r < MH; r += NGW) {
-        const int bl = r / LP, idx = r - bl * LP, b = half * HB + bl;
-        bf16* orow = XN + (size_t)r * D;
-        if (idx < PADF) { zero_row_bf16(orow, lane); continue; }
-        const float* src = idx < BLK ? a.in[1] + (size_t)(idx - PADF) * D : a.in[0] + ((size_t)b * SEQ + (idx - BLK)) * D;
+    for (int r = gw; r < MH + NMETA; r += NGW) {
+        const float* src = r < MH ? a.in[0] + ((size_t)half * MH + r) * D : a.in[1] + (size_t)(r - MH) * D;
+        bf16* orow = r < MH ? XN + (size_t)r * D : (bf16*)(a.ws + WS_XNM) + (size_t)(r - MH) * D;
         f32x4 v[4];
 #pragma unroll
         for (int j = 0; j < 4; ++j) v[j] = ((const f32x4*)src)[lane + 64 * j];
@@ -426,134 +419,82 @@
         const float ang = (float)(idx - PADF) * theta;
         rc[e] = (float)cos((double)ang); rs[e] = (float)sin((double)ang);
     }
+    { v4u* pz = (v4u*)(a.ws + WS_PROJM); const v4u z4 = zero4(); for (int i = blockIdx.x * NTHR + tid; i < PADF * PW * 2 / 16; i += gridDim.x * NTHR) pz[i] = z4; }
     xn_from_input(a, 0, gw, NGW, lane);
 }
 
 __device__ __forceinline__ void p5_norm_residual(const Args& a, int half, int layer, int gw, int NGW, int lane) {
     const float* Y = (const float*)(a.ws + WS_PROJ); float* H = (float*)(a.ws + WS_H); bf16* XN = (bf16*)(a.ws + WS_XN);
     const float* gpost = a.in[9] + layer * D;
-    for (int r = gw; r < MH; r += NGW) {
-        const int bl = r / LP, idx = r - bl * LP, b = half * HB + bl;
-        if (idx < PADF) {
-            if (layer == 0) { zero_row_bf16(XN + (size_t)r * D, lane);
-#pragma unroll
-                for (int j = 0; j < 4; ++j) ((v4u*)(H + (size_t)r * D))[lane + 64 * j] = zero4(); }
-            continue;
-        }
-        if (layer == 1 && idx < BLK) continue;
+    const int nrows = layer == 0 ? MH + NMETA : MH;
+    for (int r = gw; r < nrows; r += NGW) {
+        const bool meta = r >= MH;
+        const float* ysrc = meta ? (const float*)(a.ws + WS_YM) + (size_t)(r - MH) * D : Y + (size_t)r * D;
+        const float* hsrc = meta ? a.in[1] + (size_t)(r - MH) * D : (layer == 0 ? a.in[0] + ((size_t)half * MH + r) * D : H + (size_t)r * D);
         f32x4 y[4], h[4]; float s2 = 0.f;
-        const float* hsrc = layer == 0 ? (idx < BLK ? a.in[1] + (size_t)(idx - PADF) * D : a.in[0] + ((size_t)b * SEQ + (idx - BLK)) * D) : H + (size_t)r * D;
-#pragma unroll
-        for (int j = 0; j < 4; ++j) { y[j] = ((const f32x4*)(Y + (size_t)r * D))[lane + 64 * j]; h[j] = ((const f32x4*)hsrc)[lane + 64 * j]; s2 += (y[j].x * y[j].x + y[j].y * y[j].y) + (y[j].z * y[j].z + y[j].w * y[j].w); }
+#pragma unroll
+        for (int j = 0; j < 4; ++j) { y[j] = ((const f32x4*)ysrc)[lane + 64 * j]; h[j] = ((const f32x4*)hsrc)[lane + 64 * j]; s2 += (y[j].x * y[j].x + y[j].y * y[j].y) + (y[j].z * y[j].z + y[j].w * y[j].w); }
         const float rstd = 1.0f / sqrtf(wave_sum(s2) * (1.f / D) + RMS_EPS);
 #pragma unroll
         for (int j = 0; j < 4; ++j) { const f32x4 gg = ((const f32x4*)gpost)[lane + 64 * j];
             h[j].x += y[j].x * rstd * gg.x; h[j].y += y[j].y * rstd * gg.y; h[j].z += y[j].z * rstd * gg.z; h[j].w += y[j].w * rstd * gg.w; }
         if (layer == 0) {
-#pragma unroll
-            for (int j = 0; j < 4; ++j) ((f32x4*)(H + (size_t)r * D))[lane + 64 * j] = h[j];
-            rms_row_to_bf16(h, a.in[3] + D, XN + (size_t)r * D, lane);
+            if (!meta) {
+#pragma unroll
+                for (int j = 0; j < 4; ++j) ((f32x4*)(H + (size_t)r * D))[lane + 64 * j] = h[j];
+            }
+            rms_row_to_bf16(h, a.in[3] + D, meta ? (bf16*)(a.ws + WS_XNM) + (size_t)(r - MH) * D : XN + (size_t)r * D, lane);
         } else {
-            float* orow = a.out + ((size_t)b * SEQ + (idx - BLK)) * D;
+            float* orow = a.out + ((size_t)half * MH + r) * D;
 #pragma unroll
             for (int j = 0; j < 4; ++j) ((f32x4*)orow)[lane + 64 * j] = h[j];
         }
     }
 }
 
-__device__ __forceinline__ void attn_simple(const Args& a, int layer, int wave, int lane) {
-    const bf16* PROJ = (const bf16*)(a.ws + WS_PROJ); bf16* BR = (bf16*)(a.ws + WS_BR);
-    const float* rel_bias = a.in[2]; const float* sinks = a.in[6] + layer * 8;
-    const int gw = blockIdx.x * NWAVES + wave, NGW = gridDim.x * NWAVES;
-    for (int task = gw; task < MH * 8; task += NGW) {
-        const int r = task >> 3, hq = task & 7, hk = hq >> 2;
-        const int idx = r % LP;
-        bf16* op = BR + (size_t)r * BRW + hq * 64 + lane;
-        if (idx < PADF) { *op = 0; continue; }
-        const bf16* prow = PROJ + (size_t)r * PW;
-        float q[64];
-#pragma unroll
-        for (int c = 0; c < 8; ++c) { const v4u w = ((const v4u*)(prow + C_AQ + hq * 64))[c];
-            q[8 * c + 0] = bflo(w.x); q[8 * c + 1] = bfhi(w.x); q[8 * c + 2] = bflo(w.y); q[8 * c + 3] = bfhi(w.y); q[8 * c + 4] = bflo(w.z); q[8 * c + 5] = bfhi(w.z); q[8 * c + 6] = bflo(w.w); q[8 * c + 7] = bfhi(w.w); }
-        float s[2];
-#pragma unroll
-        for (int t = 0; t < 2; ++t) {
-            const int dist = t * 64 + lane; float acc = 0.f;
-            if (idx - dist >= PADF) {
-                const v4u* kp = (const v4u*)(PROJ + (size_t)(r - dist) * PW + C_AK + hk * 64);
-#pragma unroll
-                for (int c = 0; c < 8; ++c) { const v4u w = kp[c];
-                    acc += q[8 * c + 0] * bflo(w.x) + q[8 * c + 1] * bfhi(w.x) + q[8 * c + 2] * bflo(w.y) + q[8 * c + 3] * bfhi(w.y) + q[8 * c + 4] * bflo(w.z) + q[8 * c + 5] * bfhi(w.z) + q[8 * c + 6] * bflo(w.w) + q[8 * c + 7] * bfhi(w.w); }
-                s[t] = acc * 0.125f + rel_bias[t5_bucket(dist) * 8 + hq];
-            } else s[t] = -1e30f;
-        }
-        const float sink = sinks[hq];
-        const float m = fmaxf(wave_max(fmaxf(s[0], s[1])), sink);
-        const float e0 = __expf(s[0] - m), e1 = __expf(s[1] - m);
-        const float denom = wave_sum(e0 + e1) + __expf(sink - m);
-        const float p0 = e0 / denom, p1 = e1 / denom;
-        float o = 0.f;
-        for (int dist = 0; dist < 128; ++dist) {
-            const float pj = __shfl(dist < 64 ? p0 : p1, dist & 63);
-            if (idx - dist >= PADF) o += pj * bf2f(PROJ[(size_t)(r - dist) * PW + C_AV + hk * 64 + lane]);
-        }
-        const float g = bf2f(prow[C_AG + hq * 64 + lane]);
-        *op = (bf16)f2bf(o * silu(g));
-    }
-}
-__device__ __forceinline__ void conv_simple(const Args& a, int layer, int tid) {
-    const bf16* PROJ = (const bf16*)(a.ws + WS_PROJ); bf16* BR = (bf16*)(a.ws + WS_BR);
-    const float* cw = a.in[5] + layer * 3 * 512;
-    for (int i = blockIdx.x * NTHR + tid; i < MH * 512; i += gridDim.x * NTHR) {
-        const int r = i >> 9, c = i & 511, idx = r % LP;
-        bf16* op = BR + (size_t)r * BRW + 1024 + c;
-        if (idx < PADF) { *op = 0; continue; }
-        const bf16* p = PROJ + (size_t)r * PW + c;
-        const float u0 = bf2f(p[C_CC]) * bf2f(p[C_CX]);
-        const float u1 = idx - 1 >= PADF ? bf2f(p[C_CC - PW]) * bf2f(p[C_CX - PW]) : 0.f;
-        const float u2 = idx - 2 >= PADF ? bf2f(p[C_CC - 2 * PW]) * bf2f(p[C_CX - 2 * PW]) : 0.f;
-        const float y = cw[2 * 512 + c] * u0 + cw[512 + c] * u1 + cw[c] * u2;
-        *op = (bf16)f2bf(bf2f(p[C_CB]) * y * silu(bf2f(p[C_CG])));
-    }
-}
-__device__ __forceinline__ void ret_simple(const Args& a, int unit, LAS unsigned char* lds, int tid, int wave, int lane) {
-    const bf16* PROJ = (const bf16*)(a.ws + WS_PROJ); bf16* BR = (bf16*)(a.ws + WS_BR);
-    const float* rc = (const float*)(a.ws + WS_ROT); const float* rs = rc + LP * 64;
-    LAS float* qs = (LAS float*)lds; LAS float* ks = qs + 128; LAS float* vs = ks + 128; LAS float* red = vs + 128; LAS float* stat = red + 512;
-    const int bl = unit >> 2, h = unit & 3, e = tid & 127, dg = tid >> 7;
-    const float gamma = 1.0f - exp2f(-5.0f - (float)h);
-    float S[32];
-#pragma unroll
-    for (int i = 0; i < 32; ++i) S[i] = 0.f;
-    if (tid < 128) for (int idx = 0; idx < PADF; ++idx) BR[(size_t)(bl * LP + idx) * BRW + 512 + h * 128 + tid] = 0;
-    for (int idx = PADF; idx < LP; ++idx) {
-        const int r = bl * LP + idx; const bf16* prow = PROJ + (size_t)r * PW;
-        if (tid < 384) {
-            const int which = tid >> 7, d = tid & 127;
-            if (which == 2) vs[d] = bf2f(prow[C_RV + h * 128 + d]);
-            else { const int base = (which == 0 ? C_RQ : C_RK) + h * 128, i = d & 63; const float c = rc[idx * 64 + i], s = rs[idx * 64 + i];
-                const float t1 = bf2f(prow[base + i]), t2 = bf2f(prow[base + 64 + i]);
-                float val = d < 64 ? t1 * c - t2 * s : t1 * s + t2 * c;
-                if (which == 1) { val *= 0.08838834764831845f; ks[d] = val; } else qs[d] = val; }
-        }
-        __syncthreads();
-        float part = 0.f; const float ve = vs[e];
-#pragma unroll
-        for (int i = 0; i < 32; ++i) { S[i] = gamma * S[i] + ks[dg * 32 + i] * ve; part += qs[dg * 32 + i] * S[i]; }
-        red[dg * 128 + e] = part;
-        __syncthreads();
-        float o = 0.f, dv = 0.f;
-        if (tid < 128) { o = (red[e] + red[128 + e]) + (red[256 + e] + red[384 + e]); const float ws_ = wave_sum(o); if (lane == 0) stat[wave] = ws_; }
-        __syncthreads();
-        if (tid < 128) { const float mu = (stat[0] + stat[1]) * (1.f / 128.f); dv = o - mu; const float wq = wave_sum(dv * dv); if (lane == 0) stat[2 + wave] = wq; }
-        __syncthreads();
-        if (tid < 128) { const float var = (stat[2] + stat[3]) * (1.f / 128.f); const float on = dv / sqrtf(var + GN_EPS);
-            BR[(size_t)r * BRW + 512 + h * 128 + e] = (bf16)f2bf(on * silu(bf2f(prow[C_RG + h * 128 + e]))); }
-    }
-    __syncthreads();
-}
-
-
+typedef short bf16x8m __attribute__((ext_vector_type(8)));
+#define MFMA16(a, b, c) __builtin_amdgcn_mfma_f32_16x16x32_bf16((a), (b), (c), 0, 0, 0)
+__device__ __forceinline__ f32x4 small16_dot(const bf16* A, int lda, const bf16* Bt, int ldb, int K, int lane) {
+    const bf16* ap = A + (size_t)(lane & 15) * lda + 8 * (lane >> 4); const bf16* bp = Bt + (size_t)(lane & 15) * ldb + 8 * (lane >> 4);
+    f32x4 acc = (f32x4){0.f, 0.f, 0.f, 0.f};
+    for (int ks = 0; ks < K / 32; ++ks) acc = MFMA16(*(const bf16x8m*)(ap + 32 * ks), *(const bf16x8m*)(bp + 32 * ks), acc);
+    return acc;
+}
+__device__ __forceinline__ void meta_inproj_task(const Args& a, int layer, int nt, int lane) {
+    const f32x4 acc = small16_dot((const bf16*)(a.ws + WS_XNM), D, (const bf16*)(a.ws + WS_WIN + layer * WIN_BYTES) + (size_t)(16 * nt) * D, D, D, lane);
+    bf16* o = (bf16*)(a.ws + WS_PROJM) + (size_t)(PADF + 4 * (lane >> 4)) * PW + 16 * nt + (lane & 15);
+#pragma unroll
+    for (int r = 0; r < 4; ++r) o[(size_t)r * PW] = (bf16)f2bf(acc[r]);
+}
+__device__ __forceinline__ void meta_branch_task(const Args& a, int layer, int nt, int lane) {
+    const bf16* PM = (const bf16*)(a.ws + WS_PROJM) + (size_t)PADF * PW; const bf16* BM = (const bf16*)(a.ws + WS_BRM) + (size_t)PADF * BRW;
+    const bf16* W = (const bf16*)(a.ws + WS_WBR + layer * WBR_BYTES) + (size_t)(16 * nt) * BRW;
+    float o[4] = {0.f, 0.f, 0.f, 0.f};
+#pragma unroll
+    for (int g = 0; g < 3; ++g) {
+        const f32x4 acc = small16_dot(BM + g * 512, BRW, W + g * 512, BRW, 512, lane);
+#pragma unroll
+        for (int r = 0; r < 4; ++r) { const float mg = bf2f(PM[(size_t)(4 * (lane >> 4) + r) * PW + C_MG + g * 1024 + 16 * nt + (lane & 15)]); o[r] += acc[r] / (1.0f + __expf(-mg)); }
+    }
+    bf16* op = (bf16*)(a.ws + WS_MIXM) + (size_t)(4 * (lane >> 4)) * D + 16 * nt + (lane & 15);
+#pragma unroll
+    for (int r = 0; r < 4; ++r) op[(size_t)r * D] = (bf16)f2bf(o[r]);
+}
+__device__ __forceinline__ void meta_out_task(const Args& a, int layer, int nt, int lane) {
+    const f32x4 acc = small16_dot((const bf16*)(a.ws + WS_MIXM), D, (const bf16*)(a.ws + WS_WOUT + layer * WOUT_BYTES) + (size_t)(16 * nt) * D, D, D, lane);
+    float* o = (float*)(a.ws + WS_YM) + (size_t)(4 * (lane >> 4)) * D + 16 * nt + (lane & 15);
+#pragma unroll
+    for (int r = 0; r < 4; ++r) o[(size_t)r * D] = acc[r];
+}
+
+struct Chunk { const bf16* cur; const bf16* prev; bf16* br; int cur_from, prev_from, idx0; };
+__device__ __forceinline__ Chunk make_chunk(unsigned char* ws, int bl, int c) {
+    Chunk k;
+    const bf16* PROJ = (const bf16*)(ws + WS_PROJ); const bf16* PM = (const bf16*)(ws + WS_PROJM);
+    if (c < 0) { k.cur = PM; k.prev = nullptr; k.br = (bf16*)(ws + WS_BRM); k.cur_from = PADF; k.prev_from = BLK; k.idx0 = 0; }
+    else { const size_t r0 = (size_t)bl * SEQ + (size_t)c * BLK; k.cur = PROJ + r0 * PW; k.prev = c > 0 ? k.cur - (size_t)BLK * PW : PM; k.br = (bf16*)(ws + WS_BR) + r0 * BRW; k.cur_from = 0; k.prev_from = c > 0 ? 0 : PADF; k.idx0 = BLK + c * BLK; }
+    return k;
+}
 typedef float f32x16 __attribute__((ext_vector_type(16)));
 typedef short bf16x8 __attribute__((ext_vector_type(8)));
 #define MFMA32(a, b, c) __builtin_amdgcn_mfma_f32_32x32x16_bf16((a), (b), (c), 0, 0, 0)
@@ -565,21 +506,20 @@
 
 constexpr int AT_KP = 144, AT_VP = 520;
 constexpr int AT_K_OFF = 0, AT_VT_OFF = 256 * AT_KP, AT_BIAS_OFF = AT_VT_OFF + 64 * AT_VP, AT_END = AT_BIAS_OFF + 4 * 128 * 4;
-__device__ __forceinline__ void attn_unit(const Args& a, int layer, int unit, LAS unsigned char* lds, int tid) {
-    const bf16* PROJ = (const bf16*)(a.ws + WS_PROJ); bf16* BR = (bf16*)(a.ws + WS_BR);
+__device__ __forceinline__ void attn_unit(const Args& a, int layer, const Chunk ck, int hk, LAS unsigned char* lds, int tid) {
+    asm volatile("" : "+v"(tid));
     const int lane = tid & 63, wave = __builtin_amdgcn_readfirstlane(tid >> 6);
-    const int bl = unit / (NCH * 2), rem = unit - bl * (NCH * 2), n = rem >> 1, hk = rem & 1;
-    const int row_c0 = bl * LP + n * BLK;
 #pragma unroll
     for (int k4 = 0; k4 < 4; ++k4) {
         const int it = tid + k4 * NTHR, c = it >> 3, ch = it & 7; v4u v = zero4();
-        if (n > 0 || c >= BLK) v = *(const v4u*)(PROJ + (size_t)(row_c0 - BLK + c) * PW + C_AK + hk * 64 + ch * 8);
+        if (c >= BLK) v = *(const v4u*)(ck.cur + (size_t)(c - BLK) * PW + C_AK + hk * 64 + ch * 8);
+        else if (ck.prev) v = *(const v4u*)(ck.prev + (size_t)c * PW + C_AK + hk * 64 + ch * 8);
         *(LAS v4u*)(lds + AT_K_OFF + c * AT_KP + ch * 16) = v;
     }
 #pragma unroll
     for (int k2 = 0; k2 < 2; ++k2) {
         const int it = tid + k2 * NTHR, ch = it >> 7, i = it & 127, c0 = 2 * i; v4u v0 = zero4(), v1 = v0;
-        if (n > 0 || c0 >= BLK) { const bf16* p = PROJ + (size_t)(row_c0 - BLK + c0) * PW + C_AV + hk * 64 + ch * 8; v0 = *(const v4u*)p; v1 = *(const v4u*)(p + PW); }
+        if (c0 >= BLK || ck.prev) { const bf16* p = (c0 >= BLK ? ck.cur + (size_t)(c0 - BLK) * PW : ck.prev + (size_t)c0 * PW) + C_AV + hk * 64 + ch * 8; v0 = *(const v4u*)p; v1 = *(const v4u*)(p + PW); }
         const unsigned e0[4] = {v0.x, v0.y, v0.z, v0.w}, e1[4] = {v1.x, v1.y, v1.z, v1.w};
 #pragma unroll
         for (int k = 0; k < 4; ++k) {
@@ -595,10 +535,10 @@
     const LAS float* biasd = (const LAS float*)(lds + AT_BIAS_OFF) + g * 128;
     for (int qb2 = 0; qb2 < 2; ++qb2) {
         const int r0 = 64 * qh + 32 * qb2;
-        const size_t grow = (size_t)(row_c0 + r0 + q);
+        const bf16* qrow = ck.cur + (size_t)(r0 + q) * PW;
         bf16x8 qf[4];
 #pragma unroll
-        for (int ks = 0; ks < 4; ++ks) qf[ks] = *(const bf16x8*)(PROJ + grow * PW + C_AQ + hq * 64 + 16 * ks + 8 * h);
+        for (int ks = 0; ks < 4; ++ks) qf[ks] = *(const bf16x8*)(qrow + C_AQ + hq * 64 + 16 * ks + 8 * h);
         f32x16 sc[5];
 #pragma unroll
         for (int t = 0; t < 5; ++t) {
@@ -614,8 +554,8 @@
         for (int t = 0; t < 5; ++t)
 #pragma unroll
             for (int reg = 0; reg < 16; ++reg) {
-                const int kk = (reg & 3) + 8 * (reg >> 2) + 4 * h, dist = 128 + q - 32 * t - kk, kidx = (n - 1) * BLK + r0 + 32 * t + kk;
-                const bool ok = (dist >= 0) && (dist < 128) && (kidx >= PADF);
+                const int kk = (reg & 3) + 8 * (reg >> 2) + 4 * h, dist = 128 + q - 32 * t - kk, c = r0 + 32 * t + kk;
+                const bool ok = (dist >= 0) && (dist < 128) && (c >= BLK ? c - BLK >= ck.cur_from : c >= ck.prev_from);
                 const float s = ok ? sc[t][reg] * 0.125f + biasd[dist & 127] : -1e30f;
                 sc[t][reg] = s; mloc = fmaxf(mloc, s);
             }
@@ -644,7 +584,7 @@
                     o[db] = MFMA32(vf, pf, o[db]);
                 }
             }
-        const bf16* grp = PROJ + grow * PW + C_AG + hq * 64; bf16* orp = BR + grow * BRW + hq * 64;
+        const bf16* grp = qrow + C_AG + hq * 64; bf16* orp = ck.br + (size_t)(r0 + q) * BRW + hq * 64;
 #pragma unroll
         for (int db = 0; db < 2; ++db)
 #pragma unroll
@@ -660,58 +600,57 @@
 }
 
 constexpr int CV_RUN = 8;
-__device__ __forceinline__ void conv_item(const Args& a, int layer, int item, int lane) {
-    const bf16* PROJ = (const bf16*)(a.ws + WS_PROJ); bf16* BR = (bf16*)(a.ws + WS_BR);
+__device__ __forceinline__ void conv_item(const Args& a, int layer, const bf16* cur, const bf16* p1, const bf16* p2, bf16* out, int lane) {
+    asm volatile("" : "+v"(lane));
     const float* cw = a.in[5] + layer * 3 * 512 + lane * 8;
     float w0[8], w1[8], w2[8];
 #pragma unroll
     for (int e = 0; e < 8; ++e) { w0[e] = cw[e]; w1[e] = cw[512 + e]; w2[e] = cw[1024 + e]; }
-    const int rbeg = item * CV_RUN;
-    const int idx0 = rbeg % LP;
     float u1[8], u2[8];
 #pragma unroll
-    for (int e = 0; e < 8; ++e) { u1[e] = 0.f; u2[e] = 0.f; }
-    if (idx0 - 1 >= PADF) {
-#pragma unroll
-        for (int k = 2; k >= 1; --k) {
-            const bf16* p = PROJ + (size_t)(rbeg - k) * PW + lane * 8;
-            const v4u c = *(const v4u*)(p + C_CC), x = *(const v4u*)(p + C_CX);
-            const unsigned cc[4] = {c.x, c.y, c.z, c.w}, xx[4] = {x.x, x.y, x.z, x.w};
-#pragma unroll
-            for (int e = 0; e < 4; ++e) { const float ua = bflo(cc[e]) * bflo(xx[e]), ub = bfhi(cc[e]) * bfhi(xx[e]); if (k == 2) { u2[2 * e] = ua; u2[2 * e + 1] = ub; } else { u1[2 * e] = ua; u1[2 * e + 1] = ub; } }
-        }
+    for (int k = 2; k >= 1; --k) {
+        const bf16* p = (k == 2 ? p2 : p1) + lane * 8;
+        const v4u c = *(const v4u*)(p + C_CC), x = *(const v4u*)(p + C_CX);
+        const unsigned cc[4] = {c.x, c.y, c.z, c.w}, xx[4] = {x.x, x.y, x.z, x.w};
+#pragma unroll
+        for (int e = 0; e < 4; ++e) { const float ua = bflo(cc[e]) * bflo(xx[e]), ub = bfhi(cc[e]) * bfhi(xx[e]); if (k == 2) { u2[2 * e] = ua; u2[2 * e + 1] = ub; } else { u1[2 * e] = ua; u1[2 * e + 1] = ub; } }
     }
     for (int k = 0; k < CV_RUN; ++k) {
-        const int r = rbeg + k, idx = idx0 + k;
-        v4u outw = zero4();
-        if (idx >= PADF) {
-            const bf16* p = PROJ + (size_t)r * PW + lane * 8;
-            const v4u c = *(const v4u*)(p + C_CC), x = *(const v4u*)(p + C_CX), b = *(const v4u*)(p + C_CB), gt = *(const v4u*)(p + C_CG);
-            const unsigned cc[4] = {c.x, c.y, c.z, c.w}, xx[4] = {x.x, x.y, x.z, x.w}, bb[4] = {b.x, b.y, b.z, b.w}, gg[4] = {gt.x, gt.y, gt.z, gt.w};
-            unsigned ow[4];
-#pragma unroll
-            for (int e = 0; e < 4; ++e) {
-                const float ua = bflo(cc[e]) * bflo(xx[e]), ub = bfhi(cc[e]) * bfhi(xx[e]);
-                const float ya = w2[2 * e] * ua + w1[2 * e] * u1[2 * e] + w0[2 * e] * u2[2 * e], yb = w2[2 * e + 1] * ub + w1[2 * e + 1] * u1[2 * e + 1] + w0[2 * e + 1] * u2[2 * e + 1];
-                u2[2 * e] = u1[2 * e]; u2[2 * e + 1] = u1[2 * e + 1]; u1[2 * e] = ua; u1[2 * e + 1] = ub;
-                ow[e] = cvtpk(bflo(bb[e]) * ya * silu(bflo(gg[e])), bfhi(bb[e]) * yb * silu(bfhi(gg[e])));
-            }
-            outw = (v4u){ow[0], ow[1], ow[2], ow[3]};
-        }
-        *(v4u*)(BR + (size_t)r * BRW + 1024 + lane * 8) = outw;
-    }
-}
-
+        const bf16* p = cur + (size_t)k * PW + lane * 8;
+        const v4u c = *(const v4u*)(p + C_CC), x = *(const v4u*)(p + C_CX), b = *(const v4u*)(p + C_CB), gt = *(const v4u*)(p + C_CG);
+        const unsigned cc[4] = {c.x, c.y, c.z, c.w}, xx[4] = {x.x, x.y, x.z, x.w}, bb[4] = {b.x, b.y, b.z, b.w}, gg[4] = {gt.x, gt.y, gt.z, gt.w};
+        unsigned ow[4];
+#pragma unroll
+        for (int e = 0; e < 4; ++e) {
+            const float ua = bflo(cc[e]) * bflo(xx[e]), ub = bfhi(cc[e]) * bfhi(xx[e]);
+            const float ya = w2[2 * e] * ua + w1[2 * e] * u1[2 * e] + w0[2 * e] * u2[2 * e], yb = w2[2 * e + 1] * ub + w1[2 * e + 1] * u1[2 * e + 1] + w0[2 * e + 1] * u2[2 * e + 1];
+            u2[2 * e] = u1[2 * e]; u2[2 * e + 1] = u1[2 * e + 1]; u1[2 * e] = ua; u1[2 * e + 1] = ub;
+            ow[e] = cvtpk(bflo(bb[e]) * ya * silu(bflo(gg[e])), bfhi(bb[e]) * yb * silu(bfhi(gg[e])));
+        }
+        *(v4u*)(out + (size_t)k * BRW + 1024 + lane * 8) = (v4u){ow[0], ow[1], ow[2], ow[3]};
+    }
+}
+__device__ __forceinline__ void conv_run(const Args& a, int layer, int item, int lane) {
+    const bf16* PROJ = (const bf16*)(a.ws + WS_PROJ); const bf16* PM = (const bf16*)(a.ws + WS_PROJM);
+    if (item < MH / CV_RUN) {
+        const size_t r = (size_t)item * CV_RUN; const bf16* cur = PROJ + r * PW;
+        const bool first = (item % (SEQ / CV_RUN)) == 0;
+        conv_item(a, layer, cur, first ? PM + (size_t)127 * PW : cur - PW, first ? PM + (size_t)126 * PW : cur - 2 * (size_t)PW, (bf16*)(a.ws + WS_BR) + r * BRW, lane);
+    } else {
+        const int r = PADF + (item - MH / CV_RUN) * CV_RUN; const bf16* cur = PM + (size_t)r * PW;
+        conv_item(a, layer, cur, cur - PW, cur - 2 * (size_t)PW, (bf16*)(a.ws + WS_BRM) + (size_t)r * BRW, lane);
+    }
+}
 constexpr int RT_P = 272;
 constexpr int RT_KP = 0, RT_VT = 128 * RT_P, RT_KZT = 2 * 128 * RT_P, RT_ST = 2 * 128 * RT_P, RT_STAT = 3 * 128 * RT_P, RT_END = RT_STAT + 2 * 128 * 8;
 constexpr int KV_IMG = 128 * 128;
 
 template <bool W_KP, bool W_KZT>
-__device__ __forceinline__ void ret_stage_k(const bf16* PROJ, const float* rc, const float* rs, LAS unsigned char* lds, int row0, int n, int hd, float l2g, int wave, int lane) {
+__device__ __forceinline__ void ret_stage_k(const bf16* cur, int cidx0, const float* rc, const float* rs, LAS unsigned char* lds, int hd, float l2g, int wave, int lane) {
     const int c = wave, jp = lane, j0 = 2 * jp;
-    const bf16* p = PROJ + (size_t)(row0 + j0) * PW + C_RK + hd * 128 + c * 8;
+    const bf16* p = cur + (size_t)j0 * PW + C_RK + hd * 128 + c * 8;
     const v4u a0 = *(const v4u*)p, a1 = *(const v4u*)(p + 64), b0 = *(const v4u*)(p + PW), b1 = *(const v4u*)(p + PW + 64);
-    const int idx0 = n * BLK + j0;
+    const int idx0 = cidx0 + j0;
     const f32x4 ca0 = *(const f32x4*)(rc + idx0 * 64 + c * 8), ca1 = *(const f32x4*)(rc + idx0 * 64 + c * 8 + 4), sa0 = *(const f32x4*)(rs + idx0 * 64 + c * 8), sa1 = *(const f32x4*)(rs + idx0 * 64 + c * 8 + 4);
     const f32x4 cb0 = *(const f32x4*)(rc + (idx0 + 1) * 64 + c * 8), cb1 = *(const f32x4*)(rc + (idx0 + 1) * 64 + c * 8 + 4), sb0 = *(const f32x4*)(rs + (idx0 + 1) * 64 + c * 8), sb1 = *(const f32x4*)(rs + (idx0 + 1) * 64 + c * 8 + 4);
     const unsigned A0[4] = {a0.x, a0.y, a0.z, a0.w}, A1[4] = {a1.x, a1.y, a1.z, a1.w}, B0[4] = {b0.x, b0.y, b0.z, b0.w}, B1[4] = {b1.x, b1.y, b1.z, b1.w};
@@ -742,11 +681,11 @@
         }
     }
 }
-__device__ __forceinline__ void ret_stage_vt(const bf16* PROJ, LAS unsigned char* lds, int row0, int hd, int wave, int lane) {
+__device__ __forceinline__ void ret_stage_vt(const bf16* cur, LAS unsigned char* lds, int hd, int wave, int lane) {
 #pragma unroll
     for (int cc = 0; cc < 2; ++cc) {
         const int c = wave + 8 * cc, j0 = 2 * lane;
-        const bf16* p = PROJ + (size_t)(row0 + j0) * PW + C_RV + hd * 128 + c * 8;
+        const bf16* p = cur + (size_t)j0 * PW + C_RV + hd * 128 + c * 8;
         const v4u v0 = *(const v4u*)p, v1 = *(const v4u*)(p + PW);
         const unsigned e0[4] = {v0.x, v0.y, v0.z, v0.w}, e1[4] = {v1.x, v1.y, v1.z, v1.w};
 #pragma unroll
@@ -756,18 +695,15 @@
         }
     }
 }
-__device__ __forceinline__ void ret_kv_unit(const Args& a, bf16* kvbase, int unit, LAS unsigned char* lds, int tid) {
-    const bf16* PROJ = (const bf16*)(a.ws + WS_PROJ);
+__device__ __forceinline__ void ret_kv_unit(const Args& a, const Chunk ck, int hd, bf16* img, LAS unsigned char* lds, int tid) {
+    asm volatile("" : "+v"(tid));
     const float* rc = (const float*)(a.ws + WS_ROT); const float* rs = rc + LP * 64;
     const int lane = tid & 63, wave = __builtin_amdgcn_readfirstlane(tid >> 6);
-    const int bh = unit / NCH, n = unit - bh * NCH, bl = bh >> 2, hd = bh & 3;
     const float l2g = log2f(1.0f - exp2f(-5.0f - (float)hd));
     const int it = wave & 3, eh = wave >> 2, q = lane & 31, h = lane >> 5;
-    const int row0 = bl * LP + n * BLK;
-    ret_stage_k<false, true>(PROJ, rc, rs, lds, row0, n, hd, l2g, wave, lane);
-    ret_stage_vt(PROJ, lds, row0, hd, wave, lane);
+    ret_stage_k<false, true>(ck.cur, ck.idx0, rc, rs, lds, hd, l2g, wave, lane);
+    ret_stage_vt(ck.cur, lds, hd, wave, lane);
     __syncthreads();
-    bf16* img = kvbase + (size_t)unit * KV_IMG;
 #pragma unroll
     for (int eb = 0; eb < 2; ++eb) {
         const int et = 2 * eh + eb;
@@ -788,24 +724,22 @@
     }
     __syncthreads();
 }
-__device__ __forceinline__ void ret_out_unit(const Args& a, const bf16* kvbase, int unit, LAS unsigned char* lds, int tid) {
-    const bf16* PROJ = (const bf16*)(a.ws + WS_PROJ); bf16* BR = (bf16*)(a.ws + WS_BR);
+__device__ __forceinline__ void ret_out_unit(const Args& a, const Chunk ck, int hd, const bf16* kv0, int nprev, const bf16* kvm, LAS unsigned char* lds, int tid) {
+    asm volatile("" : "+v"(tid));
     const float* rc = (const float*)(a.ws + WS_ROT); const float* rs = rc + LP * 64;
     const int lane = tid & 63, wave = __builtin_amdgcn_readfirstlane(tid >> 6);
-    const int bh = unit / NCH, n = unit - bh * NCH, bl = bh >> 2, hd = bh & 3;
     const float l2g = log2f(1.0f - exp2f(-5.0f - (float)hd));
     const int it = wave & 3, eh = wave >> 2, q = lane & 31, h = lane >> 5;
-    const int row0 = bl * LP + n * BLK;
     {
         f32x16 Sacc[2];
 #pragma unroll
         for (int b = 0; b < 2; ++b)
 #pragma unroll
             for (int i = 0; i < 16; ++i) Sacc[b][i] = 0.f;
-        const bf16* img0 = kvbase + (size_t)(bh * NCH) * KV_IMG + (wave * 2 * 64 + lane) * 16;
-        for (int m = 0; m < n; ++m) {
-            const float w = exp2f(128.0f * (float)(n - 1 - m) * l2g);
-            const v4u* ip = (const v4u*)(img0 + (size_t)m * KV_IMG);
+        const int loff = (wave * 2 * 64 + lane) * 16;
+        for (int m = (kvm ? -1 : 0); m < nprev; ++m) {
+            const float w = exp2f(128.0f * (float)(nprev - 1 - m) * l2g);
+            const v4u* ip = (const v4u*)((m < 0 ? kvm : kv0 + (size_t)m * KV_IMG) + loff);
             const v4u x0 = ip[0], x1 = ip[1], y0 = ip[64 * 2], y1 = ip[64 * 2 + 1];
             const unsigned X[8] = {x0.x, x0.y, x0.z, x0.w, x1.x, x1.y, x1.z, x1.w}, Y[8] = {y0.x, y0.y, y0.z, y0.w, y1.x, y1.y, y1.z, y1.w};
 #pragma unroll
@@ -819,12 +753,12 @@
                 *(LAS v2u*)(lds + RT_ST + (32 * (2 * eh + eb) + q) * RT_P + (32 * it + 8 * g4 + 4 * h) * 2) = w;
             }
     }
-    ret_stage_k<true, false>(PROJ, rc, rs, lds, row0, n, hd, l2g, wave, lane);
-    ret_stage_vt(PROJ, lds, row0, hd, wave, lane);
+    ret_stage_k<true, false>(ck.cur, ck.idx0, rc, rs, lds, hd, l2g, wave, lane);
+    ret_stage_vt(ck.cur, lds, hd, wave, lane);
     bf16x8 qf[8];
     {
-        const int il = 32 * it + q, idx = n * BLK + il;
-        const bf16* p = PROJ + (size_t)(row0 + il) * PW + C_RQ + hd * 128;
+        const int il = 32 * it + q, idx = ck.idx0 + il;
+        const bf16* p = ck.cur + (size_t)il * PW + C_RQ + hd * 128;
 #pragma unroll
         for (int ks = 0; ks < 4; ++ks) {
             const int d0 = 16 * ks + 8 * h;
@@ -902,8 +836,7 @@
         const float mean = 0.5f * (m0 + m1), dm = m0 - m1;
         const float var = (q0 + q1 + 32.0f * dm * dm) * (1.0f / 128.0f);
         const float rstd = 1.0f / sqrtf(var + GN_EPS);
-        const size_t grow = (size_t)(row0 + 32 * it + q);
-        const bf16* grp = PROJ + grow * PW + C_RG + hd * 128; bf16* orp = BR + grow * BRW + 512 + hd * 128;
+        const bf16* grp = ck.cur + (size_t)(32 * it + q) * PW + C_RG + hd * 128; bf16* orp = ck.br + (size_t)(32 * it + q) * BRW + 512 + hd * 128;
 #pragma unroll
         for (int eb = 0; eb < 2; ++eb)
 #pragma unroll
@@ -931,9 +864,6 @@
 #ifndef PROBE_REP
 #define PROBE_REP -1
 #endif
-#ifndef MIX_SIMPLE
-#define MIX_SIMPLE 0
-#endif
 #ifndef MK_PER_STEP
 #define MK_PER_STEP 0
 #endif
@@ -944,26 +874,38 @@
         p0_prologue(args, lds, tid, wave, lane);
     } else {
         const int q = s - 1, hl = q / NPH, ph = q - hl * NPH, half = hl >> 1, layer = hl & 1;
-        bf16* kvb = (bf16*)(args.ws + WS_KV);
+        bf16* KV = (bf16*)(args.ws + WS_KV); bf16* KVM = (bf16*)(args.ws + WS_KVM);
         if (ph == 0) {
+            for (int nt = gw; nt < PW / 16; nt += NGW) meta_inproj_task(args, layer, nt, lane);
             pg8::Gemm g{(const pg8::bf16_t*)(args.ws + WS_XN), (const pg8::bf16_t*)(args.ws + WS_WIN + layer * WIN_BYTES), MH, PW, D};
             pg8::StaticOrder S; S.init(MH, PW, G, bid);
             pg8::EpiBf16 E{(pg8::bf16_t*)(args.ws + WS_PROJ), PW};
             pg8::gemm_phase<pg8::EpiBf16, pg8::StaticOrder, true, true>(lds + RING_OFF, g, S, E, tid);
         } else if (ph == 1) {
-            const int NATT = HB * NCH * 2, NKV = HB * 4 * NCH;
-            for (int rep = 0; rep < PROBE_ATT; ++rep) for (int u = bid; u < NATT; u += G) attn_unit(args, layer, u, lds, tid);
-            for (int rep = 0; rep < PROBE_RET; ++rep) for (int u = G - 1 - bid; u < NKV; u += G) ret_kv_unit(args, kvb, u, lds, tid);
-            for (int rep = 0; rep < PROBE_CONV; ++rep) for (int it = gw; it < MH / CV_RUN; it += NGW) conv_item(args, layer, it, lane);
+            const int NATT = HB * NCB * 2 + (layer == 0 ? 2 : 0), NKV = HB * 4 * NCB + 4, NCV = MH / CV_RUN + (layer == 0 ? 2 : 0);
+            for (int rep = 0; rep < PROBE_ATT; ++rep) for (int u = bid; u < NATT; u += G) {
+                if (u < HB * NCB * 2) attn_unit(args, layer, make_chunk(args.ws, u / (NCB * 2), (u % (NCB * 2)) >> 1), u & 1, lds, tid);
+                else attn_unit(args, layer, make_chunk(args.ws, 0, -1), u & 1, lds, tid);
+            }
+            for (int rep = 0; rep < PROBE_RET; ++rep) for (int u = G - 1 - bid; u < NKV; u += G) {
+                if (u < HB * 4 * NCB) { const int bh = u / NCB, c = u % NCB; ret_kv_unit(args, make_chunk(args.ws, bh >> 2, c), bh & 3, KV + (size_t)u * KV_IMG, lds, tid); }
+                else { const int hd = u - HB * 4 * NCB; ret_kv_unit(args, make_chunk(args.ws, 0, -1), hd, KVM + (size_t)hd * KV_IMG, lds, tid); }
+            }
+            for (int rep = 0; rep < PROBE_CONV; ++rep) for (int it = gw; it < NCV; it += NGW) conv_run(args, layer, it, lane);
         } else if (ph == 2) {
-            const int NKV = HB * 4 * NCH;
-            for (int rep = 0; rep < PROBE_RET; ++rep) for (int j = bid; j < NKV; j += G) { const int n = NCH - 1 - j / (HB * 4), bh = j % (HB * 4); ret_out_unit(args, kvb, bh * NCH + n, lds, tid); }
+            const int NOUT = HB * 4 * NCB + (layer == 0 ? 4 : 0);
+            for (int rep = 0; rep < PROBE_RET; ++rep) for (int j = bid; j < NOUT; j += G) {
+                if (j < HB * 4 * NCB) { const int c = NCB - 1 - j / (HB * 4), bh = j % (HB * 4); ret_out_unit(args, make_chunk(args.ws, bh >> 2, c), bh & 3, KV + (size_t)(bh * NCB) * KV_IMG, c, KVM + (size_t)(bh & 3) * KV_IMG, lds, tid); }
+                else { const int hd = j - HB * 4 * NCB; ret_out_unit(args, make_chunk(args.ws, 0, -1), hd, KV, 0, nullptr, lds, tid); }
+            }
         } else if (ph == 3) {
+            if (layer == 0 && wave == 0 && bid < D / 16) meta_branch_task(args, layer, bid, lane);
             pg8::Gemm g{(const pg8::bf16_t*)(args.ws + WS_BR), (const pg8::bf16_t*)(args.ws + WS_WBR + layer * WBR_BYTES), MH, D, BRW};
             pg8::StaticOrder S; S.init(MH, D, G, bid);
             pg8::EpiGate E{(pg8::bf16_t*)(args.ws + WS_XN), D, (const pg8::bf16_t*)(args.ws + WS_PROJ) + C_MG};
             pg8::gemm_phase<pg8::EpiGate, pg8::StaticOrder, true, true>(lds + RING_OFF, g, S, E, tid);
         } else if (ph == 4) {
+            if (layer == 0 && wave == 0 && bid < D / 16) meta_out_task(args, layer, bid, lane);
             pg8::Gemm g{(const pg8::bf16_t*)(args.ws + WS_XN), (const pg8::bf16_t*)(args.ws + WS_WOUT + layer * WOUT_BYTES), MH, D, D};
             pg8::StaticOrder S; S.init(MH, D, G, bid);
             pg8::EpiF32 E{(float*)(args.ws + WS_PROJ), D};
```

Measured after the change: 2.655 ms. 1.15x faster.
